# Performance work log

Hardware: AMD Instinct MI355X
Metric: run time of the kernel (lower is better)

Reference implementation:

```python
"""Hybrid decoder layer: macaron SwiGLU FFN pair around a parallel-head-group token mixer.

Each layer, with every sub-layer wrapped in sandwich RMSNorm (pre-norm and post-norm):
  x = x + 1/2 * post(FFN_1(pre(x)))
  x = x + post(W_o [ RWKV7_group(h) ; DiffAttn_group(h) ]),  h = pre(x)
  x = x + 1/2 * post(FFN_2(pre(x)))
The mixing width (D_MODEL) is split into two head groups: 8 RWKV-7 heads (512 ch) and
4 differential-attention heads (512 ch). Both read the same normed input through ONE
combined input projection whose columns are partitioned among the groups; their
outputs are concatenated and mapped back by ONE output projection. Attention is NoPE.
Input x: (BATCH, SEQ, D_MODEL) float32; output: (BATCH, SEQ, D_MODEL).
"""
import math
import jax, jax.numpy as jnp
from jax import lax
import numpy as np

D_MODEL = 1024
BATCH = 4
SEQ = 4096
DEPTH = 1

RWKV_HEADS = 8
RWKV_HEAD = 64
RWKV_W = RWKV_HEADS * RWKV_HEAD
DIFF_HEADS = 4
DIFF_QK = 64
DIFF_V = 2 * DIFF_QK
DIFF_W = DIFF_HEADS * DIFF_V
MIX_W = RWKV_W + DIFF_W
DECAY_LORA = 64
ICLR_LORA = 64
GATE_LORA = 160
RWKV_COLS = [RWKV_W, RWKV_W, RWKV_W, DECAY_LORA, ICLR_LORA, GATE_LORA]
SHIFT_COLS = sum(RWKV_COLS)
DIFF_COLS = [DIFF_HEADS * 2 * DIFF_QK, DIFF_HEADS * 2 * DIFF_QK, DIFF_W]
PROJ_W = SHIFT_COLS + sum(DIFF_COLS)
D_FF = 2816
FFN_RES = 0.5
Q_BLOCK = 128
NORM_EPS = 1e-6
GN_EPS = 64e-5
SUBLN_EPS = 1e-5


def _split(t, widths):
    idx = [int(v) for v in np.cumsum(widths)[:-1]]
    return jnp.split(t, idx, axis=-1)


def rmsnorm(x, g, eps=NORM_EPS):
    xf = x.astype(jnp.float32)
    y = xf * lax.rsqrt(jnp.mean(xf * xf, axis=-1, keepdims=True) + eps)
    return (y * g.astype(jnp.float32)).astype(x.dtype)


def swiglu(x, w_gate, w_up, w_down):
    return (jax.nn.silu(x @ w_gate) * (x @ w_up)) @ w_down


def token_shift(p):
    return jnp.pad(p, ((0, 0), (1, 0), (0, 0)))[:, :-1]


def rwkv7_scan(r, w, k, v, a, b):
    """Generalised delta-rule recurrence, per head (state S: value x key):
    S_t = S_{t-1} diag(w_t) + (S_{t-1} a_t) b_t^T + v_t k_t^T ;  y_t = S_t r_t.
    All inputs (B, T, H, N) float32; returns (B, T, H, N)."""
    B, T, H, N = r.shape

    def step(S, inp):
        r_t, w_t, k_t, v_t, a_t, b_t = inp
        sa = jnp.einsum('bhij,bhj->bhi', S, a_t)
        S = (S * w_t[:, :, None, :] + sa[..., None] * b_t[:, :, None, :]
             + v_t[..., None] * k_t[:, :, None, :])
        y = jnp.einsum('bhij,bhj->bhi', S, r_t)
        return S, y

    S0 = jnp.zeros((B, H, N, N), jnp.float32)
    xs = tuple(jnp.moveaxis(t, 1, 0) for t in (r, w, k, v, a, b))
    _, ys = lax.scan(step, S0, xs)
    return jnp.moveaxis(ys, 0, 1)


def rwkv7_group(p_r, p_k, p_v, p_wd, p_ad, p_gd, w0, w_up, a0, a_up, g_up,
                k_k, k_a, r_k, gn_w, gn_b):
    """RWKV-7 time mixing on its head group. Inputs are already token-shifted projections."""
    B, T, _ = p_r.shape
    H, N = RWKV_HEADS, RWKV_HEAD
    f32 = jnp.float32
    logw = -jax.nn.softplus(-(w0 + jnp.tanh(p_wd) @ w_up)) - 0.5
    decay = jnp.exp(-jnp.exp(logw.astype(f32)))
    iclr = jax.nn.sigmoid(a0 + p_ad @ a_up)
    gate = jax.nn.sigmoid(p_gd) @ g_up
    kk = (p_k * k_k).reshape(B, T, H, N).astype(f32)
    kk = kk * lax.rsqrt(jnp.maximum(jnp.sum(kk * kk, -1, keepdims=True), 1e-24))
    k = p_k * (1.0 + (iclr - 1.0) * k_a)
    hs = lambda t: t.reshape(B, T, H, N).astype(f32)
    r_h, k_h, v_h, a_h = hs(p_r), hs(k), hs(p_v), hs(iclr)
    y = rwkv7_scan(r_h, hs(decay), k_h, v_h, -kk, kk * a_h)
    mu = jnp.mean(y, -1, keepdims=True)
    var = jnp.mean(jnp.square(y - mu), -1, keepdims=True)
    y = (y - mu) * lax.rsqrt(var + GN_EPS)
    y = y * gn_w.reshape(H, N).astype(f32) + gn_b.reshape(H, N).astype(f32)
    y = y + jnp.sum(r_h * k_h * r_k.astype(f32), -1, keepdims=True) * v_h
    y = y.reshape(B, T, RWKV_W)
    return (y * gate.astype(f32)).astype(p_r.dtype)


def diff_attention_group(q, k, v, lam_q1, lam_k1, lam_q2, lam_k2, subln_w, lambda_init):
    """Causal differential attention (NoPE): (softmax(Q1K1^T) - lambda softmax(Q2K2^T)) V,
    per-head RMSNorm, scaled by (1 - lambda_init). Swept over 128-query blocks."""
    B, T, _ = q.shape
    H, D = DIFF_HEADS, DIFF_QK
    f32 = jnp.float32
    nb = T // Q_BLOCK
    qh = q.reshape(B, nb, Q_BLOCK, H, 2, D).transpose(1, 0, 2, 3, 4, 5).astype(f32)
    kh = k.reshape(B, T, H, 2, D).astype(f32)
    vh = v.reshape(B, T, H, DIFF_V).astype(f32)
    lam = (jnp.exp(jnp.sum(lam_q1.astype(f32) * lam_k1.astype(f32)))
           - jnp.exp(jnp.sum(lam_q2.astype(f32) * lam_k2.astype(f32))) + lambda_init)
    scale = D ** -0.5
    key_pos = jnp.arange(T)

    def block(args):
        qi, i = args
        s = jnp.einsum('bqhcd,bkhcd->bhcqk', qi, kh) * scale
        q_pos = i * Q_BLOCK + jnp.arange(Q_BLOCK)
        mask = key_pos[None, :] <= q_pos[:, None]
        s = jnp.where(mask, s, -jnp.inf)
        p = jax.nn.softmax(s, axis=-1)
        pd = p[:, :, 0] - lam * p[:, :, 1]
        return jnp.einsum('bhqk,bkhe->bqhe', pd, vh)

    o = lax.map(block, (qh, jnp.arange(nb)))
    o = jnp.moveaxis(o, 0, 1).reshape(B, T, H, DIFF_V)
    o = o * lax.rsqrt(jnp.mean(o * o, -1, keepdims=True) + SUBLN_EPS) * subln_w.astype(f32)
    o = o * (1.0 - lambda_init)
    return o.reshape(B, T, DIFF_W).astype(q.dtype)


def setup_inputs(seed: int = 0) -> dict:
    key = jax.random.key(seed)
    ks = iter(jax.random.split(key, 48))
    L, D, F = DEPTH, D_MODEL, D_FF
    nrm = lambda shape, s: jax.random.normal(next(ks), shape, jnp.float32) * s
    gain = lambda shape: 1.0 + nrm(shape, 0.02)
    n = jnp.arange(RWKV_W, dtype=jnp.float32) / (RWKV_W - 1)
    decay_speed = -7.0 + 5.0 * n ** 0.85 + 0.5
    return {
        "x": jax.random.normal(next(ks), (BATCH, SEQ, D), jnp.float32),
        "ffn1_pre_g": gain((L, D)),
        "ffn1_post_g": gain((L, D)),
        "ffn1_w_gate": nrm((L, D, F), D ** -0.5),
        "ffn1_w_up": nrm((L, D, F), D ** -0.5),
        "ffn1_w_down": nrm((L, F, D), F ** -0.5),
        "mix_pre_g": gain((L, D)),
        "mix_post_g": gain((L, D)),
        "w_in": nrm((L, D, PROJ_W), D ** -0.5),
        "shift_mu": jax.random.uniform(next(ks), (L, SHIFT_COLS), jnp.float32),
        "w_o": nrm((L, MIX_W, D), MIX_W ** -0.5),
        "rwkv_w0": decay_speed[None, :] + nrm((L, RWKV_W), 0.1),
        "rwkv_w_up": nrm((L, DECAY_LORA, RWKV_W), 0.5 * DECAY_LORA ** -0.5),
        "rwkv_a0": nrm((L, RWKV_W), 0.1),
        "rwkv_a_up": nrm((L, ICLR_LORA, RWKV_W), 0.5 * ICLR_LORA ** -0.5),
        "rwkv_g_up": nrm((L, GATE_LORA, RWKV_W), GATE_LORA ** -0.5),
        "rwkv_k_k": 0.85 + nrm((L, RWKV_W), 0.02),
        "rwkv_k_a": gain((L, RWKV_W)),
        "rwkv_r_k": nrm((L, RWKV_HEADS, RWKV_HEAD), 0.1),
        "rwkv_gn_w": gain((L, RWKV_W)),
        "rwkv_gn_b": nrm((L, RWKV_W), 0.02),
        "diff_lam_q1": nrm((L, DIFF_QK), 0.1),
        "diff_lam_k1": nrm((L, DIFF_QK), 0.1),
        "diff_lam_q2": nrm((L, DIFF_QK), 0.1),
        "diff_lam_k2": nrm((L, DIFF_QK), 0.1),
        "diff_subln_w": gain((L, DIFF_V)),
        "ffn2_pre_g": gain((L, D)),
        "ffn2_post_g": gain((L, D)),
        "ffn2_w_gate": nrm((L, D, F), D ** -0.5),
        "ffn2_w_up": nrm((L, D, F), D ** -0.5),
        "ffn2_w_down": nrm((L, F, D), F ** -0.5),
    }


def reference(x, ffn1_pre_g, ffn1_post_g, ffn1_w_gate, ffn1_w_up, ffn1_w_down,
              mix_pre_g, mix_post_g, w_in, shift_mu, w_o,
              rwkv_w0, rwkv_w_up, rwkv_a0, rwkv_a_up, rwkv_g_up, rwkv_k_k, rwkv_k_a,
              rwkv_r_k, rwkv_gn_w, rwkv_gn_b,
              diff_lam_q1, diff_lam_k1, diff_lam_q2, diff_lam_k2, diff_subln_w,
              ffn2_pre_g, ffn2_post_g, ffn2_w_gate, ffn2_w_up, ffn2_w_down):
    for l in range(DEPTH):
        lambda_init = 0.8 - 0.6 * math.exp(-0.3 * l)
        h = rmsnorm(x, ffn1_pre_g[l])
        x = x + FFN_RES * rmsnorm(swiglu(h, ffn1_w_gate[l], ffn1_w_up[l], ffn1_w_down[l]), ffn1_post_g[l])
        h = rmsnorm(x, mix_pre_g[l])
        p = h @ w_in[l]
        p_rw, p_diff = p[..., :SHIFT_COLS], p[..., SHIFT_COLS:]
        p_rw = p_rw + (token_shift(p_rw) - p_rw) * shift_mu[l]
        p_r, p_k, p_v, p_wd, p_ad, p_gd = _split(p_rw, RWKV_COLS)
        q_d, k_d, v_d = _split(p_diff, DIFF_COLS)
        y_rwkv = rwkv7_group(p_r, p_k, p_v, p_wd, p_ad, p_gd,
                             rwkv_w0[l], rwkv_w_up[l], rwkv_a0[l], rwkv_a_up[l], rwkv_g_up[l],
                             rwkv_k_k[l], rwkv_k_a[l], rwkv_r_k[l], rwkv_gn_w[l], rwkv_gn_b[l])
        y_diff = diff_attention_group(q_d, k_d, v_d, diff_lam_q1[l], diff_lam_k1[l],
                                      diff_lam_q2[l], diff_lam_k2[l], diff_subln_w[l], lambda_init)
        y = jnp.concatenate([y_rwkv, y_diff], axis=-1) @ w_o[l]
        x = x + rmsnorm(y, mix_post_g[l])
        h = rmsnorm(x, ffn2_pre_g[l])
        x = x + FFN_RES * rmsnorm(swiglu(h, ffn2_w_gate[l], ffn2_w_up[l], ffn2_w_down[l]), ffn2_post_g[l])
    return x
```

## Files before the change

### kernel.hip

```cpp
#include <hip/hip_runtime.h>
#include <hip/hip_cooperative_groups.h>
#include <cstdio>
#include <cstdint>
namespace cg = cooperative_groups;
namespace pg8 {
#define PG8_LAS __attribute__((address_space(3)))
typedef unsigned short bf16_t;
typedef short bf16x8 __attribute__((ext_vector_type(8)));
typedef float f32x4 __attribute__((ext_vector_type(4)));
typedef unsigned u32x4 __attribute__((ext_vector_type(4)));
constexpr int BM = 256, BK = 64, HALF = 128, HTB = HALF * BK * 2  , STAGE_BYTES = 8 * HTB, NXCD = 8, WGM = 8;

__host__ __device__ __forceinline__ int lds_byte(int r, int c) { const int st = (r >> 4) * 2 + (c >> 5), rr = r & 15, cc = c & 31, ob = rr * 64 + cc * 2; return st * 1024 + (ob ^ (((ob >> 9) & 1) << 5)); }
__host__ __device__ __forceinline__ void stage_rc(int b, int& R, int& C) { const int st = b / 1024, sb = b % 1024, swz = sb ^ (((sb >> 9) & 1) << 5); R = (st >> 1) * 16 + swz / 64; C = (st & 1) * 32 + (swz % 64) / 2; }
__host__ __device__ __forceinline__ int perm32(int rho) { const int n = rho >> 4, i = rho & 15; return 8 * (i >> 2) + 4 * n + (i & 3); }

struct Unit { int pm, pn; };
struct Gemm { const bf16_t* A; const bf16_t* Bt; int M, N, K; };

struct StaticOrder {
    int nM, nN, nwg, G, c;
    __host__ __device__ void init(int M, int N, int G_, int c_) { nM = M / BM; nN = N / BM; nwg = nM * nN; G = G_; c = c_; }
    __host__ __device__ bool next(int i, Unit& u) const {
        const long L = (long)i * G + c; if (L >= nwg) return false;
        int wgid = (int)L; { const int q = nwg / NXCD, r = nwg % NXCD, xcd = wgid % NXCD, off = wgid / NXCD; wgid = (xcd < r ? xcd * (q + 1) : r * (q + 1) + (xcd - r) * q) + off; }
        const int nig = WGM * nN, gid = wgid / nig, fm = gid * WGM, gsz = (nM - fm) < WGM ? (nM - fm) : WGM;
        u.pm = fm + ((wgid % nig) % gsz); u.pn = (wgid % nig) / gsz; return true;
    }
    __device__ __forceinline__ void a_ready(const Unit&) const {}
    __device__ __forceinline__ void done(const Unit&) const {}
};

__device__ __forceinline__ unsigned cvt_pk_bf16(float lo, float hi) { unsigned r; asm volatile("v_cvt_pk_bf16_f32 %0, %1, %2" : "=v"(r) : "v"(lo), "v"(hi)); return r; }
__device__ __forceinline__ float silu_mul(float g, float u) { return g * __builtin_amdgcn_rcpf(1.0f + __builtin_amdgcn_exp2f(-1.4426950408889634f * g)) * u; }
struct EpiSwiGLU {
    static constexpr bool PERM = true, AFTER_DRAIN = false;
    bf16_t* O; int ldc;
    __device__ __forceinline__ void operator()(const f32x4 (&acc)[2][2][4][2], const Unit& u, int wr, int wc, int fr, int fq) const {
        const int row0 = u.pm * BM + wr * 64 + fr, col0 = u.pn * HALF + wc * 32 + 8 * fq;
#pragma unroll
        for (int ai = 0; ai < 2; ++ai)
#pragma unroll
            for (int m = 0; m < 4; ++m) { bf16_t* rowp = O + (size_t)(row0 + ai * HALF + m * 16) * ldc + col0;
                const f32x4 g0 = acc[ai][0][m][0], g1 = acc[ai][0][m][1], u0 = acc[ai][1][m][0], u1 = acc[ai][1][m][1];
                u32x4 w; w.x = cvt_pk_bf16(silu_mul(g0[0], u0[0]), silu_mul(g0[1], u0[1])); w.y = cvt_pk_bf16(silu_mul(g0[2], u0[2]), silu_mul(g0[3], u0[3]));
                w.z = cvt_pk_bf16(silu_mul(g1[0], u1[0]), silu_mul(g1[1], u1[1])); w.w = cvt_pk_bf16(silu_mul(g1[2], u1[2]), silu_mul(g1[3], u1[3]));
                *(u32x4*)rowp = w; }
    }
};
struct EpiF32 {
    static constexpr bool PERM = false, AFTER_DRAIN = false;
    float* O; int ldc;
    __device__ __forceinline__ void operator()(const f32x4 (&acc)[2][2][4][2], const Unit& u, int wr, int wc, int fr, int fq) const {
        const int row0 = u.pm * BM + wr * 64 + fr, col0 = u.pn * BM + wc * 32 + 4 * fq;
#pragma unroll
        for (int ai = 0; ai < 2; ++ai)
#pragma unroll
            for (int m = 0; m < 4; ++m) { float* rowp = O + (size_t)(row0 + ai * HALF + m * 16) * ldc + col0;
#pragma unroll
                for (int bj = 0; bj < 2; ++bj)
#pragma unroll
                    for (int n = 0; n < 2; ++n) *(f32x4*)(rowp + bj * HALF + n * 16) = acc[ai][bj][m][n]; }
    }
};
struct EpiP {
    static constexpr bool PERM = true, AFTER_DRAIN = false;
    bf16_t* O0; int ld0; bf16_t* O1; int ld1;
    __device__ __forceinline__ void operator()(const f32x4 (&acc)[2][2][4][2], const Unit& u, int wr, int wc, int fr, int fq) const {
        const int row0 = u.pm * BM + wr * 64 + fr; const bool first = u.pn < 8;
        bf16_t* base = first ? O0 : O1; const int ldc = first ? ld0 : ld1; const int col0 = (first ? u.pn : u.pn - 8) * BM + wc * 32 + 8 * fq;
#pragma unroll
        for (int ai = 0; ai < 2; ++ai)
#pragma unroll
            for (int m = 0; m < 4; ++m) { bf16_t* rowp = base + (size_t)(row0 + ai * HALF + m * 16) * ldc + col0;
#pragma unroll
                for (int bj = 0; bj < 2; ++bj) { const f32x4 v0 = acc[ai][bj][m][0], v1 = acc[ai][bj][m][1];
                    u32x4 w; w.x = cvt_pk_bf16(v0[0], v0[1]); w.y = cvt_pk_bf16(v0[2], v0[3]); w.z = cvt_pk_bf16(v1[0], v1[1]); w.w = cvt_pk_bf16(v1[2], v1[3]);
                    *(u32x4*)(rowp + bj * HALF) = w; } }
    }
};

template <class Epi, class Sched, bool ALIGN_EPI = false, bool SP2 = false>
__device__ __forceinline__ void gemm_phase(PG8_LAS unsigned char* lds, const Gemm g, const Sched& S, const Epi& E) {
    const int tid = threadIdx.x, wid = __builtin_amdgcn_readfirstlane(tid >> 6), lane = tid & 63, wr = wid >> 2, wc = wid & 3, fr = lane & 15, fq = lane >> 4;
    const int K = g.K, nt = K / BK;
    unsigned voffA[2], voffB[2];
#pragma unroll
    for (int i = 0; i < 2; ++i) { int R, C; stage_rc(tid * 16 + i * 8192, R, C); const int Rb = Epi::PERM ? ((R & ~31) + perm32(R & 31)) : R;
        voffA[i] = (unsigned)(R * K + C) * 2u; voffB[i] = (unsigned)(Rb * K + C) * 2u; }
    const size_t kstep = (size_t)(BK * 2);
    const size_t hstep = (size_t)HALF * K * 2;
    const size_t tstep = 2 * hstep;
    const unsigned ldsw = (unsigned)wid * 1024u;
    const int aoff = lds_byte(wr * 64 + fr, fq * 8), boff = lds_byte(wc * 32 + fr, fq * 8);
#define PG8_SA(b, h) (((b) * 2 + (h)) * HTB)
#define PG8_SB(b, h) ((4 + (b) * 2 + (h)) * HTB)
#define PG8_STAGE(bufoff, gbase, voff) do { _Pragma("unroll") for (int _i = 0; _i < 2; ++_i) \
        __builtin_amdgcn_global_load_lds((const unsigned*)((const char*)(gbase) + (voff)[_i]), (PG8_LAS unsigned*)(lds + (bufoff) + ldsw + _i * 8192), 16, 0, 0); } while (0)
#define PG8_LDA(dst, b, h) do { _Pragma("unroll") for (int m = 0; m < 4; ++m) _Pragma("unroll") for (int k = 0; k < 2; ++k) dst[m][k] = *(const PG8_LAS bf16x8*)(lds + PG8_SA(b, h) + aoff + m * 2048 + k * 1024); } while (0)
#define PG8_LDB(dst, b, h) do { _Pragma("unroll") for (int n = 0; n < 2; ++n) _Pragma("unroll") for (int k = 0; k < 2; ++k) dst[n][k] = *(const PG8_LAS bf16x8*)(lds + PG8_SB(b, h) + boff + n * 2048 + k * 1024); } while (0)
#define PG8_MMA(ai, bj, At, Bt) do { __builtin_amdgcn_s_setprio(1); _Pragma("unroll") for (int m = 0; m < 4; ++m) _Pragma("unroll") for (int n = 0; n < 2; ++n) _Pragma("unroll") for (int k = 0; k < 2; ++k) \
        acc[ai][bj][m][n] = __builtin_amdgcn_mfma_f32_16x16x32_bf16(Bt[n][k], At[m][k], acc[ai][bj][m][n], 0, 0, 0); __builtin_amdgcn_s_setprio(0); } while (0)
#define PG8_WAIT_V(n) asm volatile("s_waitcnt vmcnt(" #n ")" ::: "memory")
#define PG8_WAIT_L(n) asm volatile("s_waitcnt lgkmcnt(" #n ")" ::: "memory")
#define PG8_BAR __builtin_amdgcn_s_barrier()
#define PG8_SCHED __builtin_amdgcn_sched_barrier(0)
    Unit cur, nxt; int ui = 0;
    if (!S.next(0, cur)) return;
    f32x4 acc[2][2][4][2];
#pragma unroll
    for (int a = 0; a < 2; ++a)
#pragma unroll
        for (int b = 0; b < 2; ++b)
#pragma unroll
            for (int m = 0; m < 4; ++m)
#pragma unroll
                for (int n = 0; n < 2; ++n) acc[a][b][m][n] = (f32x4){0.f, 0.f, 0.f, 0.f};
    bf16x8 At[4][2], B0[2][2], B1[2][2];
    const char* cA = (const char*)g.A + (size_t)cur.pm * tstep; const char* cB = (const char*)g.Bt + (size_t)cur.pn * tstep;
    S.a_ready(cur);
    if constexpr (SP2) {
        PG8_STAGE(PG8_SB(0, 0), cB, voffB); PG8_STAGE(PG8_SB(0, 1), cB + hstep, voffB); PG8_STAGE(PG8_SA(0, 0), cA, voffA); PG8_STAGE(PG8_SA(0, 1), cA + hstep, voffA);
        if (wr == 1) PG8_BAR;
        PG8_WAIT_V(2); PG8_BAR;
        PG8_STAGE(PG8_SB(1, 0), cB + kstep, voffB); PG8_STAGE(PG8_SA(1, 0), cA + kstep, voffA); PG8_STAGE(PG8_SB(1, 1), cB + hstep + kstep, voffB);
        PG8_WAIT_V(6); PG8_BAR;
    } else {
        PG8_STAGE(PG8_SB(0, 0), cB, voffB); PG8_STAGE(PG8_SA(0, 0), cA, voffA); PG8_STAGE(PG8_SB(0, 1), cB + hstep, voffB); PG8_STAGE(PG8_SA(0, 1), cA + hstep, voffA);
        if (wr == 1) PG8_BAR;
        PG8_WAIT_V(4); PG8_BAR;
        PG8_STAGE(PG8_SB(1, 0), cB + kstep, voffB); PG8_STAGE(PG8_SA(1, 0), cA + kstep, voffA); PG8_STAGE(PG8_SB(1, 1), cB + hstep + kstep, voffB);
        PG8_WAIT_V(6); PG8_BAR;
    }
    for (;;) {
        const bool has_next = S.next(ui + 1, nxt);
        const char* nA = has_next ? (const char*)g.A + (size_t)nxt.pm * tstep : cA; const char* nB = has_next ? (const char*)g.Bt + (size_t)nxt.pn * tstep : cB;
        for (int t = 0; t < nt; t += 2) {
            const bool last = (t == nt - 2);
            const char* a1 = cA + (size_t)(t + 1) * kstep;
            const char* a2 = last ? nA : cA + (size_t)(t + 2) * kstep; const char* b2 = last ? nB : cB + (size_t)(t + 2) * kstep;
            const char* a3 = a2 + kstep; const char* b3 = b2 + kstep;
            if (last && has_next) S.a_ready(nxt);
            if constexpr (SP2) {
            PG8_LDB(B0, 0, 0); PG8_LDB(B1, 0, 1); PG8_SCHED; PG8_LDA(At, 0, 0); PG8_STAGE(PG8_SA(1, 1), a1 + hstep, voffA);
            PG8_WAIT_V(8); PG8_WAIT_L(0); PG8_BAR; PG8_MMA(0, 0, At, B0); PG8_MMA(0, 1, At, B1); PG8_BAR; PG8_SCHED;
            PG8_LDA(At, 0, 1); PG8_STAGE(PG8_SB(0, 0), b2, voffB); PG8_STAGE(PG8_SB(0, 1), b2 + hstep, voffB); PG8_STAGE(PG8_SA(0, 0), a2, voffA);
            PG8_WAIT_V(8); PG8_WAIT_L(0); PG8_BAR; PG8_MMA(1, 0, At, B0); PG8_MMA(1, 1, At, B1); PG8_BAR; PG8_SCHED;
            PG8_LDB(B0, 1, 0); PG8_LDB(B1, 1, 1); PG8_SCHED; PG8_LDA(At, 1, 0); PG8_STAGE(PG8_SA(0, 1), a2 + hstep, voffA);
            PG8_WAIT_V(8); PG8_WAIT_L(0); PG8_BAR; PG8_MMA(0, 0, At, B0); PG8_MMA(0, 1, At, B1); PG8_BAR; PG8_SCHED;
            PG8_LDA(At, 1, 1); PG8_STAGE(PG8_SB(1, 0), b3, voffB); PG8_STAGE(PG8_SB(1, 1), b3 + hstep, voffB); PG8_STAGE(PG8_SA(1, 0), a3, voffA);
            PG8_WAIT_V(8); PG8_WAIT_L(0); PG8_BAR; PG8_MMA(1, 0, At, B0); PG8_MMA(1, 1, At, B1); PG8_BAR; PG8_SCHED;
            } else {
            PG8_LDB(B0, 0, 0); PG8_SCHED; PG8_LDA(At, 0, 0); PG8_STAGE(PG8_SA(1, 1), a1 + hstep, voffA);
            PG8_WAIT_L(8); PG8_BAR; PG8_WAIT_L(0); PG8_MMA(0, 0, At, B0); PG8_BAR; PG8_SCHED;
            PG8_LDB(B1, 0, 1); PG8_STAGE(PG8_SB(0, 0), b2, voffB);
            PG8_BAR; PG8_WAIT_L(0); PG8_MMA(0, 1, At, B1); PG8_BAR;
            PG8_LDA(At, 0, 1); PG8_STAGE(PG8_SA(0, 0), a2, voffA);
            PG8_BAR; PG8_WAIT_L(0); PG8_MMA(1, 0, At, B0); PG8_BAR; PG8_SCHED;
            PG8_STAGE(PG8_SB(0, 1), b2 + hstep, voffB);
            PG8_WAIT_V(6); PG8_BAR; PG8_MMA(1, 1, At, B1); PG8_BAR;
            PG8_LDB(B0, 1, 0); PG8_SCHED; PG8_LDA(At, 1, 0); PG8_STAGE(PG8_SA(0, 1), a2 + hstep, voffA);
            PG8_WAIT_L(8); PG8_BAR; PG8_WAIT_L(0); PG8_MMA(0, 0, At, B0); PG8_BAR; PG8_SCHED;
            PG8_LDB(B1, 1, 1); PG8_STAGE(PG8_SB(1, 0), b3, voffB);
            PG8_BAR; PG8_WAIT_L(0); PG8_MMA(0, 1, At, B1); PG8_BAR;
            PG8_LDA(At, 1, 1); PG8_STAGE(PG8_SA(1, 0), a3, voffA);
            PG8_BAR; PG8_WAIT_L(0); PG8_MMA(1, 0, At, B0); PG8_BAR; PG8_SCHED;
            PG8_STAGE(PG8_SB(1, 1), b3 + hstep, voffB);
            PG8_WAIT_V(6); PG8_BAR; PG8_MMA(1, 1, At, B1); PG8_BAR;
            }
        }
        if constexpr (ALIGN_EPI) { if (wr == 0) PG8_BAR; }
        if constexpr (!Epi::AFTER_DRAIN) { E(acc, cur, wr, wc, fr, fq); S.done(cur); }
        if (!has_next) break;
#pragma unroll
        for (int a = 0; a < 2; ++a)
#pragma unroll
            for (int b = 0; b < 2; ++b)
#pragma unroll
                for (int m = 0; m < 4; ++m)
#pragma unroll
                    for (int n = 0; n < 2; ++n) acc[a][b][m][n] = (f32x4){0.f, 0.f, 0.f, 0.f};
        cur = nxt; cA = nA; cB = nB; ++ui;
        if constexpr (ALIGN_EPI) { if (wr == 1) PG8_BAR; }
    }
    PG8_WAIT_V(0);
    if constexpr (!ALIGN_EPI) { if (wr == 0) PG8_BAR; }
    PG8_BAR;
    if constexpr (Epi::AFTER_DRAIN) { E.fused(acc, cur, wr, wc, fr, fq, lds, wid, lane); S.done(cur); }
#undef PG8_SA
#undef PG8_SB
#undef PG8_STAGE
#undef PG8_LDA
#undef PG8_LDB
#undef PG8_MMA
#undef PG8_WAIT_V
#undef PG8_WAIT_L
#undef PG8_BAR
#undef PG8_SCHED
}
}
#include <hip/hip_bf16.h>
#include <cmath>
namespace attn_body {
using bf16=__hip_bfloat16;
using bf16x8=__attribute__((ext_vector_type(8)))short;
using s16x4=__attribute__((ext_vector_type(4)))short;
using f32x16=__attribute__((ext_vector_type(16)))float;
using u32x4=__attribute__((ext_vector_type(4)))unsigned;
constexpr int BATCH=4,NHEAD=16,SEQ=4096,D=64,PD=1536,PO=1024;
constexpr int NW=8,QBLK=32,QB=QBLK*NW,KVBLK=64,NQB=SEQ/QB;
constexpr int ATTN_UNIT_ROWS=QB;
__device__ __forceinline__ int crow(int r,int hi){return (r&3)+8*(r>>2)+4*hi;}
#define SBAR() __builtin_amdgcn_sched_barrier(0)
__device__ __forceinline__ void cmask(f32x16&p0,f32x16&p1,int jb,int qrel,int hi){
  const float NEG=-INFINITY; int kb=64*jb+4*hi;
  #pragma unroll
  for(int r=0;r<16;++r){int kv=kb+(r&3)+8*(r>>2); if(kv>qrel)p0[r]=NEG; if(kv+32>qrel)p1[r]=NEG;}
}

constexpr int NSLOT=3, SLOTB=8192;
constexpr int LDS_K=0, LDS_V=NSLOT*SLOTB, LDS_WS=2*NSLOT*SLOTB, LDS_OST=LDS_WS+NW*64*4, LDS_BYTES=LDS_OST+NW*4096;
constexpr float C2=0.125f*1.4426950408889634f;
__device__ __forceinline__ void glds16(const void*gsrc,unsigned lds_dst){unsigned keep;
  asm volatile("s_mov_b32 %0, m0\n\ts_mov_b32 m0, %2\n\ts_nop 0\n\tglobal_load_lds_dwordx4 %1, off\n\ts_mov_b32 m0, %0":"=&s"(keep):"v"(gsrc),"s"(lds_dst):"memory");}
__device__ __forceinline__ float max3f(float a,float b,float c){float r;asm("v_max3_f32 %0, %1, %2, %3":"=v"(r):"v"(a),"v"(b),"v"(c));return r;}
__device__ __forceinline__ float max2f(float a,float b){float r;asm("v_max_f32_e32 %0, %1, %2":"=v"(r):"v"(a),"v"(b));return r;}
__device__ __forceinline__ float fadd_s(float a,float b){float r;asm("v_add_f32_e32 %0, %1, %2":"=v"(r):"v"(a),"v"(b));return r;}
__device__ __forceinline__ float fsub_s(float a,float b){float r;asm("v_sub_f32_e32 %0, %1, %2":"=v"(r):"v"(a),"v"(b));return r;}
typedef float f32x2_t __attribute__((ext_vector_type(2))); typedef __bf16 bf16x2_t __attribute__((ext_vector_type(2)));
__device__ __forceinline__ unsigned cvtpk_s(float lo,float hi){f32x2_t v={lo,hi};bf16x2_t b=__builtin_convertvector(v,bf16x2_t);return __builtin_bit_cast(unsigned,b);}
#define WAIT_BAR(N) asm volatile("s_waitcnt vmcnt(" #N ") lgkmcnt(0)\n\ts_barrier":::"memory")

__device__ __forceinline__ void qkt(f32x16&p0,f32x16&p1,const char*Kslot,const bf16x8*qr,const f32x16&negm,int r32,int hi){
  const char*kb=Kslot+hi*1024+r32*16;
  #pragma unroll
  for(int d0=0;d0<4;++d0){
    const bf16x8 b0=*reinterpret_cast<const bf16x8*>(kb+d0*2048);
    const bf16x8 b1=*reinterpret_cast<const bf16x8*>(kb+d0*2048+512);
    if(d0==0){p0=__builtin_amdgcn_mfma_f32_32x32x16_bf16(b0,qr[0],negm,0,0,0);p1=__builtin_amdgcn_mfma_f32_32x32x16_bf16(b1,qr[0],negm,0,0,0);}
    else{p0=__builtin_amdgcn_mfma_f32_32x32x16_bf16(b0,qr[d0],p0,0,0,0);p1=__builtin_amdgcn_mfma_f32_32x32x16_bf16(b1,qr[d0],p1,0,0,0);}}
}
typedef __attribute__((address_space(3))) const char* lds_cptr;
typedef short v4i16_t __attribute__((ext_vector_type(4)));
__device__ __forceinline__ void kload8(bf16x8*kf,lds_cptr kp){
  kf[0]=*(const __attribute__((address_space(3))) bf16x8*)(kp);      kf[1]=*(const __attribute__((address_space(3))) bf16x8*)(kp+512);
  kf[2]=*(const __attribute__((address_space(3))) bf16x8*)(kp+2048); kf[3]=*(const __attribute__((address_space(3))) bf16x8*)(kp+2560);
  kf[4]=*(const __attribute__((address_space(3))) bf16x8*)(kp+4096); kf[5]=*(const __attribute__((address_space(3))) bf16x8*)(kp+4608);
  kf[6]=*(const __attribute__((address_space(3))) bf16x8*)(kp+6144); kf[7]=*(const __attribute__((address_space(3))) bf16x8*)(kp+6656);
}
__device__ __forceinline__ void kload2(bf16x8*kf,lds_cptr kp,int j){ kf[2*j]=*(const __attribute__((address_space(3))) bf16x8*)(kp+j*2048); kf[2*j+1]=*(const __attribute__((address_space(3))) bf16x8*)(kp+j*2048+512); }
__device__ __forceinline__ s16x4 vtr(lds_cptr p){ return __builtin_bit_cast(s16x4,__builtin_amdgcn_ds_read_tr16_b64_v4i16((__attribute__((address_space(3))) v4i16_t*)p)); }
__device__ __forceinline__ float rowmax(const f32x16&p0,const f32x16&p1){
  float a=max3f(p0[0],p0[1],p1[0]),b=max3f(p0[2],p0[3],p1[1]);a=max3f(a,p1[2],p1[3]);
  #pragma unroll
  for(int r=4;r<16;r+=4){a=max3f(a,p0[r],p0[r+1]);b=max3f(b,p0[r+2],p0[r+3]);a=max3f(a,p1[r],p1[r+1]);b=max3f(b,p1[r+2],p1[r+3]);}
  const float m=max2f(a,b);
  auto rr=__builtin_amdgcn_permlane32_swap(__float_as_uint(m),__float_as_uint(m),false,false);
  return max2f(__uint_as_float(rr[0]),__uint_as_float(rr[1]));
}
__device__ __forceinline__ void pv(f32x16*o,int vb,bf16x8 pa0,bf16x8 pa1,bf16x8 pa2,bf16x8 pa3){
  #pragma unroll
  for(int d0=0;d0<2;++d0){s16x4 lo[4],hi[4];
    #pragma unroll
    for(int ks=0;ks<4;++ks){
      asm volatile("ds_read_b64_tr_b16 %0,%1 offset:%c2":"=&v"(lo[ks]):"v"(vb),"i"(d0*4096+ks*1024):"memory");
      asm volatile("ds_read_b64_tr_b16 %0,%1 offset:%c2":"=&v"(hi[ks]):"v"(vb),"i"(d0*4096+ks*1024+512):"memory");}
    asm volatile("s_waitcnt lgkmcnt(0)":::"memory");SBAR();
    #define PK(k) (bf16x8){lo[k][0],lo[k][1],lo[k][2],lo[k][3],hi[k][0],hi[k][1],hi[k][2],hi[k][3]}
    o[d0]=__builtin_amdgcn_mfma_f32_32x32x16_bf16(pa0,PK(0),o[d0],0,0,0);
    o[d0]=__builtin_amdgcn_mfma_f32_32x32x16_bf16(pa1,PK(1),o[d0],0,0,0);
    o[d0]=__builtin_amdgcn_mfma_f32_32x32x16_bf16(pa2,PK(2),o[d0],0,0,0);
    o[d0]=__builtin_amdgcn_mfma_f32_32x32x16_bf16(pa3,PK(3),o[d0],0,0,0);
    #undef PK
  }
}

#ifndef ATTN_STORE16
#define ATTN_STORE16(p,v) (*(u32x4*)(p)=(v))
#endif
template<int THRL> __device__ __forceinline__ void attn_unit(int b,int h,int qb,const bf16*Q,const bf16*__restrict__ K,const bf16*__restrict__ V,bf16*O,char*shm){
  const int tid=threadIdx.x,lane=tid&63,r32=lane&31,hi=lane>>5; const int wid=__builtin_amdgcn_readfirstlane(tid>>6);
  const long rowbase=(long)b*SEQ; const int q0=qb*QB;
  const int qcol=(h>>1)*64, kcol=512+(h>>1)*64, vcol=1024+(h>>2)*128+(h&1)*64, ocol=h*64;
  const bf16*Qw=Q+(rowbase+q0+wid*QBLK)*PD+qcol;
  const bf16*Kh=K+rowbase*PD+kcol,*Vh=V+rowbase*PD+vcol;
  const unsigned lds0=(unsigned)(uintptr_t)shm;
  float*wsf=(float*)(shm+LDS_WS)+wid*64;
  const bf16*ksrc=Kh+(long)lane*PD+wid*8;
  const bf16*vsrc=Vh+(long)(16*(wid&3)+(lane>>2))*PD+(wid>>2)*32+(lane&3)*8;
  const unsigned kdst=lds0+LDS_K+wid*1024, vdst=lds0+LDS_V+wid*1024;
  #define DMA_K(t,slot) glds16(ksrc+(long)(t)*KVBLK*PD,(unsigned)__builtin_amdgcn_readfirstlane(kdst+(slot)))
  #define DMA_V(t,slot) glds16(vsrc+(long)(t)*KVBLK*PD,(unsigned)__builtin_amdgcn_readfirstlane(vdst+(slot)))
  const int vb0=(int)(lds0+LDS_V)+((lane>>4)&1)*32+(lane&3)*8+(4*hi+((lane&15)>>2))*64;
  const char*Kbase=shm+LDS_K; bf16x8 kf[8];
  const lds_cptr shm3=(lds_cptr)shm; const lds_cptr kp0=shm3+LDS_K+hi*1024+r32*16; const lds_cptr vp0=shm3+LDS_V+((lane>>4)&1)*32+(lane&3)*8+(4*hi+((lane&15)>>2))*64;
  const int NT=(q0+QB)/KVBLK;
  DMA_K(0,0);DMA_V(0,0);DMA_K(1,SLOTB);
  bf16x8 qr[4];
  #pragma unroll
  for(int d0=0;d0<4;++d0)qr[d0]=*reinterpret_cast<const bf16x8*>(&Qw[(long)r32*PD+d0*16+hi*8]);
  float mhat=0.f,l_reg=0.f;f32x16 o[2];o[0]=f32x16{};o[1]=f32x16{};f32x16 negm=f32x16{};asm volatile("":"+v"(negm));
  const int qrel=wid*QBLK+r32;
  #define CMASK(P0,P1,t) do{int jb_=(t)-(NT-4); if(jb_>=0)cmask(P0,P1,jb_,qrel,hi);}while(0)
  bool resc=false;
  #define START(P0,P1) do{ const float rm=rowmax(P0,P1); resc=false; \
    { const float dl=rm; mhat=fadd_s(mhat,dl); \
      _Pragma("unroll") for(int r=0;r<16;++r){P0[r]=fsub_s(P0[r],dl);P1[r]=fsub_s(P1[r],dl);} \
      _Pragma("unroll") for(int r=0;r<16;++r)negm[r]=-mhat; asm volatile("":"+v"(negm)); } \
    _Pragma("unroll") for(int r=0;r<16;++r)P0[r]=__builtin_amdgcn_exp2f(P0[r]); }while(0)
  #define RESC() do{ if(resc){ asm volatile("s_waitcnt lgkmcnt(0)":::"memory"); \
      _Pragma("unroll") for(int d_=0;d_<2;++d_) _Pragma("unroll") for(int r=0;r<16;++r)o[d_][r]*=wsf[crow(r,hi)]; } }while(0)
  f32x16 pA0,pA1,pB0,pB1;
  int sl_prev=0,sl_cur=0,sl_next=SLOTB;
  #define ROT() do{sl_prev=sl_cur;sl_cur=sl_next;sl_next=(sl_next==(NSLOT-1)*SLOTB)?0:sl_next+SLOTB;}while(0)
  DMA_K(2,2*SLOTB);
  WAIT_BAR(3);
  qkt(pA0,pA1,Kbase,qr,negm,r32,hi);asm volatile("s_nop 15\n\ts_nop 7":"+v"(pA0),"+v"(pA1));CMASK(pA0,pA1,0);
  START(pA0,pA1);
  _Pragma("unroll") for(int r=0;r<16;++r)pA1[r]=__builtin_amdgcn_exp2f(pA1[r]);
  WAIT_BAR(0);
  DMA_K(3,0);DMA_V(1,SLOTB);
  ROT();
  kload8(kf,kp0+sl_cur);
  WAIT_BAR(2);
  s16x4 vlo[8],vhi[8]; u32x4 pw0,pw1,pw2,pw3;
  #define PKW(P,B) cvtpk_s(P[B],P[B+1])
  #define PAF(k) __builtin_bit_cast(bf16x8,pw##k)
  #define VFR(i) (bf16x8){vlo[i][0],vlo[i][1],vlo[i][2],vlo[i][3],vhi[i][0],vhi[i][1],vhi[i][2],vhi[i][3]}
  #define PIN(x) asm volatile("":"+v"(x))
  #define MX3(a,b,c) __builtin_fmaxf(__builtin_fmaxf((a),(b)),(c))
  #define GAPA(MF,A0,A1,A2,A3,W0,W1,PW) do{ MF; sacc+=A0; sacc+=A1; sacc+=A2; sacc+=A3; PIN(sacc); W0; W1; PIN(PW); SBAR(); }while(0)
  #define EX(v) __builtin_amdgcn_exp2f(v)
  #define GAPB(MF,X,B) do{ MF; X[B]=EX(X[B]); X[B+1]=EX(X[B+1]); X[B+2]=EX(X[B+2]); X[B+3]=EX(X[B+3]); PIN(X); SBAR(); }while(0)
  #define VRD(i) do{ vlo[i]=vtr(vp_+(((i)>>2)*4096+((i)&3)*1024)); vhi[i]=vtr(vp_+(((i)>>2)*4096+((i)&3)*1024+512)); }while(0)
  #define KRD(G,j) do{ if(G){ kload2(kf,kp0+sl_next,j); SBAR(); } }while(0)
  #define STEP(C0,C1,P0,P1,t,GK,GV,GL) do{ SBAR(); \
    const lds_cptr vp_=vp0+sl_prev; \
    VRD(0); SBAR(); float sacc=(P0[0]+P0[1]); \
    GAPA(C0=__builtin_amdgcn_mfma_f32_32x32x16_bf16(kf[0],qr[0],negm,0,0,0), P0[2],P0[3],P0[4],P0[5],     pw0[0]=PKW(P0,0), pw0[1]=PKW(P0,2), pw0); \
    VRD(4); SBAR(); GAPA(C1=__builtin_amdgcn_mfma_f32_32x32x16_bf16(kf[1],qr[0],negm,0,0,0), P0[6],P0[7],P0[8],P0[9],     pw0[2]=PKW(P0,4), pw0[3]=PKW(P0,6), pw0); \
    VRD(1); SBAR(); GAPA(C0=__builtin_amdgcn_mfma_f32_32x32x16_bf16(kf[2],qr[1],C0,0,0,0),   P0[10],P0[11],P0[12],P0[13], pw1[0]=PKW(P0,8), pw1[1]=PKW(P0,10), pw1); \
    VRD(5); SBAR(); GAPA(C1=__builtin_amdgcn_mfma_f32_32x32x16_bf16(kf[3],qr[1],C1,0,0,0),   P0[14],P0[15],P1[0],P1[1],   pw1[2]=PKW(P0,12),pw1[3]=PKW(P0,14), pw1); \
    VRD(2); SBAR(); GAPA(C0=__builtin_amdgcn_mfma_f32_32x32x16_bf16(kf[4],qr[2],C0,0,0,0),   P1[2],P1[3],P1[4],P1[5],     pw2[0]=PKW(P1,0), pw2[1]=PKW(P1,2), pw2); \
    VRD(6); SBAR(); GAPA(C1=__builtin_amdgcn_mfma_f32_32x32x16_bf16(kf[5],qr[2],C1,0,0,0),   P1[6],P1[7],P1[8],P1[9],     pw2[2]=PKW(P1,4), pw2[3]=PKW(P1,6), pw2); \
    VRD(3); SBAR(); GAPA(C0=__builtin_amdgcn_mfma_f32_32x32x16_bf16(kf[6],qr[3],C0,0,0,0),   P1[10],P1[11],P1[12],P1[13], pw3[0]=PKW(P1,8), pw3[1]=PKW(P1,10), pw3); \
    VRD(7); SBAR(); GAPA(C1=__builtin_amdgcn_mfma_f32_32x32x16_bf16(kf[7],qr[3],C1,0,0,0),   P1[14],P1[15],0.f,0.f,       pw3[2]=PKW(P1,12),pw3[3]=PKW(P1,14), pw3); \
    l_reg+=sacc; \
    if(GK){DMA_K((t)+3,sl_cur);} if(GV){DMA_V((t)+1,sl_next);} \
    CMASK(C0,C1,t); \
    { float a=MX3(C0[0],C0[1],C1[0]),b=MX3(C0[2],C0[3],C1[1]); a=MX3(a,C1[2],C1[3]); \
      _Pragma("unroll") for(int r=4;r<16;r+=4){a=MX3(a,C0[r],C0[r+1]);b=MX3(b,C0[r+2],C0[r+3]);a=MX3(a,C1[r],C1[r+1]);b=MX3(b,C1[r+2],C1[r+3]);} \
      float rm=__builtin_fmaxf(a,b); { auto rr=__builtin_amdgcn_permlane32_swap(__float_as_uint(rm),__float_as_uint(rm),false,false); rm=__builtin_fmaxf(__uint_as_float(rr[0]),__uint_as_float(rr[1])); } \
      resc=false; \
      if(__builtin_expect(__any(rm>(float)THRL),0)){ const float dl=__builtin_fmaxf(rm,0.f); mhat+=dl; \
        _Pragma("unroll") for(int r=0;r<16;++r){C0[r]-=dl;C1[r]-=dl;} \
        _Pragma("unroll") for(int r=0;r<16;++r)negm[r]=-mhat; asm volatile("":"+v"(negm)); \
        const float f=__builtin_amdgcn_exp2f(-dl); l_reg*=f; if(hi==0)wsf[r32]=f; resc=true; } } \
    SBAR(); \
    GAPB(o[0]=__builtin_amdgcn_mfma_f32_32x32x16_bf16(PAF(0),VFR(0),o[0],0,0,0), C0,0); \
    GAPB(o[1]=__builtin_amdgcn_mfma_f32_32x32x16_bf16(PAF(0),VFR(4),o[1],0,0,0), C0,4); \
    KRD(GL,0); GAPB(o[0]=__builtin_amdgcn_mfma_f32_32x32x16_bf16(PAF(1),VFR(1),o[0],0,0,0), C0,8); \
    KRD(GL,1); GAPB(o[1]=__builtin_amdgcn_mfma_f32_32x32x16_bf16(PAF(1),VFR(5),o[1],0,0,0), C0,12); \
    KRD(GL,2); GAPB(o[0]=__builtin_amdgcn_mfma_f32_32x32x16_bf16(PAF(2),VFR(2),o[0],0,0,0), C1,0); \
    KRD(GL,3); GAPB(o[1]=__builtin_amdgcn_mfma_f32_32x32x16_bf16(PAF(2),VFR(6),o[1],0,0,0), C1,4); \
    GAPB(o[0]=__builtin_amdgcn_mfma_f32_32x32x16_bf16(PAF(3),VFR(3),o[0],0,0,0), C1,8); \
    GAPB(o[1]=__builtin_amdgcn_mfma_f32_32x32x16_bf16(PAF(3),VFR(7),o[1],0,0,0), C1,12); \
    }while(0)
  int t=1;
  #undef CMASK
  #define CMASK(P0,P1,t) do{}while(0)
  for(;t+5<NT;t+=2){
    STEP(pB0,pB1,pA0,pA1,t,true,true,true);     WAIT_BAR(2); RESC(); ROT();
    STEP(pA0,pA1,pB0,pB1,t+1,true,true,true);   WAIT_BAR(2); RESC(); ROT();
  }
  #undef CMASK
  #define CMASK(P0,P1,t) do{int jb_=(t)-(NT-4); if(jb_>=0)cmask(P0,P1,jb_,qrel,hi);}while(0)
  #define ENDW(tt) do{ if((tt)+3<NT){WAIT_BAR(2);} else if((tt)+2<NT){WAIT_BAR(1);} else {WAIT_BAR(0);} }while(0)
  for(;t+1<NT;t+=2){
    STEP(pB0,pB1,pA0,pA1,t,(t+3<NT),(t+1<NT),(t+1<NT));       ENDW(t);   RESC(); ROT();
    STEP(pA0,pA1,pB0,pB1,t+1,(t+4<NT),(t+2<NT),(t+2<NT));     ENDW(t+1); RESC(); ROT();
  }
  STEP(pB0,pB1,pA0,pA1,NT-1,false,false,false); RESC();
  { float sacc=pB0[0]+pB0[1]; _Pragma("unroll") for(int r=2;r<16;++r)sacc+=pB0[r]; _Pragma("unroll") for(int r=0;r<16;++r)sacc+=pB1[r]; l_reg+=sacc;
    pw0=(u32x4){PKW(pB0,0),PKW(pB0,2),PKW(pB0,4),PKW(pB0,6)};pw1=(u32x4){PKW(pB0,8),PKW(pB0,10),PKW(pB0,12),PKW(pB0,14)};pw2=(u32x4){PKW(pB1,0),PKW(pB1,2),PKW(pB1,4),PKW(pB1,6)};pw3=(u32x4){PKW(pB1,8),PKW(pB1,10),PKW(pB1,12),PKW(pB1,14)};
    SBAR(); pv(o,vb0+sl_cur,PAF(0),PAF(1),PAF(2),PAF(3)); }
  #undef PKW
  #undef PAF
  #undef VFR
  #undef PIN
  #undef MX3
  #undef GAPA
  #undef GAPB
  #undef EX
  #undef VRD
  #undef KRD
  #undef STEP
  #undef ENDW
  {auto rr=__builtin_amdgcn_permlane32_swap(__float_as_uint(l_reg),__float_as_uint(l_reg),false,false);l_reg=__uint_as_float(rr[0])+__uint_as_float(rr[1]);}
  if(hi==0)wsf[32+r32]=l_reg;asm volatile("s_waitcnt lgkmcnt(0)":::"memory");
  float rli[16];
  #pragma unroll
  for(int r=0;r<16;++r)rli[r]=__builtin_amdgcn_rcpf(wsf[32+crow(r,hi)]);
  bf16*Ow=O+(rowbase+q0+wid*QBLK)*PO+ocol;
  { bf16*stg=(bf16*)(shm+LDS_OST)+wid*2048;
    #pragma unroll
    for(int r=0;r<16;++r){const int orow=crow(r,hi);
      #pragma unroll
      for(int d0=0;d0<2;++d0)stg[orow*64+d0*32+r32]=__float2bfloat16(o[d0][r]*rli[r]);}
    asm volatile("s_waitcnt lgkmcnt(0)":::"memory");
    #pragma unroll
    for(int i=0;i<4;++i){const int row=i*8+(lane>>3),ch=lane&7; const u32x4 v=*(const u32x4*)(stg+row*64+ch*8); ATTN_STORE16(Ow+(long)row*PO+ch*8,v);} }
  asm volatile("s_waitcnt lgkmcnt(0)\n\ts_barrier":::"memory");
  #undef DMA_K
  #undef DMA_V
  #undef CMASK
  #undef START
  #undef RESC
  #undef ROT
}
constexpr int ATTN_LDS_BYTES=LDS_BYTES;
#undef SBAR
#undef WAIT_BAR
}
constexpr int NWAVES = 8;
constexpr int BATCH = 4, T = 4096, D = 1024, FF = 2816, M = BATCH * T;
constexpr int NGU = 2 * FF;
constexpr int RW_H = 8, RW_N = 64, RW_W = 512;
constexpr int SHIFT_COLS = 1824, PROJ_W = 3360;
constexpr int PRW = 2048, PDF = 1536, NPW = PRW + PDF;
constexpr int CH = 64, NCH = T / CH, NITEM = BATCH * RW_H * NCH;
constexpr float NORM_EPS = 1e-6f, GN_EPS = 64e-5f, SUBLN_EPS = 1e-5f, LAMBDA_INIT = 0.2f;
#ifndef MK_PER_PHASE
#define MK_PER_PHASE 0
#endif
constexpr int N_PHASES = 13;

constexpr size_t MiB = 1u << 20;
constexpr size_t WS_CTL = 0, CTL_ZERO_BYTES = 32768;
constexpr size_t WS_LORA = 1 * MiB;
constexpr size_t WS_WGU1 = 2 * MiB, WS_WD1 = 13 * MiB, WS_WIN = 19 * MiB, WS_WO = 26 * MiB, WS_WGU2 = 28 * MiB, WS_WD2 = 39 * MiB;
constexpr size_t WS_S = 2 * MiB;
constexpr size_t WS_XN = 48 * MiB;
constexpr size_t WS_PT = 48 * MiB, WS_QC = 64 * MiB;
constexpr size_t WS_ACT = 80 * MiB;
constexpr size_t WS_PRW = 80 * MiB, WS_PDF = 144 * MiB;
constexpr size_t WS_O = 80 * MiB, WS_YMIX = 112 * MiB;
constexpr size_t WS_VB = 192 * MiB, WS_G = 208 * MiB, WS_RP = 224 * MiB, WS_Y0 = 240 * MiB;
constexpr size_t WS_Y = 192 * MiB;
constexpr size_t WS_YM = 144 * MiB;
constexpr size_t WS_END = 256 * MiB;
constexpr int CW_QUEUE = 64, CW_BAR = 4096;
constexpr size_t WS_PRM = 65536;

constexpr int ARR = 64 * 72 * 2;
constexpr int L_AT = 0, L_BT = ARR, L_KT = 2 * ARR, L_RT = 3 * ARR, L_ATT = 4 * ARR, L_VT = 5 * ARR, L_BH = 6 * ARR, L_KH = 7 * ARR;
constexpr int L_M = 8 * ARR, L_MT = 9 * ARR, L_TT = 10 * ARR, L_NAK = 11 * ARR, L_NRK = 12 * ARR, L_NRB = 13 * ARR;
constexpr int L_APT = L_AT, L_W1T = L_BT, L_U0T = L_KT;
constexpr int L_XW = L_M, L_XA = L_M + ARR, L_XG = L_M + 2 * ARR;
constexpr int FARR = 64 * 65 * 4;
constexpr int L_WL = L_M, L_AL = L_M + FARR, L_GL = L_M + 2 * FARR;
constexpr int L_GT = 14 * ARR;
constexpr int L_WC = L_GT + 2048;
constexpr int L_MISC = L_WC + 256;
constexpr int LDS_BYTES = 150 * 1024;
static_assert(L_GL + FARR <= L_GT && L_XG + 64 * 168 * 2 <= L_GT && L_MISC + 64 <= LDS_BYTES, "LDS map");
constexpr int L_YL = 0;

#define GAS __attribute__((address_space(1)))
#define LAS __attribute__((address_space(3)))
typedef unsigned short bf16;
typedef unsigned v4u __attribute__((ext_vector_type(4)));
typedef unsigned v2u __attribute__((ext_vector_type(2)));
typedef float f32x4 __attribute__((ext_vector_type(4)));
typedef short bf16x8 __attribute__((ext_vector_type(8)));
#define LDS_WAIT() asm volatile("s_waitcnt lgkmcnt(0)" ::: "memory")
__device__ __forceinline__ unsigned f2bf(float f) { unsigned u = __builtin_bit_cast(unsigned, f); return (u + 0x7fffu + ((u >> 16) & 1u)) >> 16; }
__device__ __forceinline__ unsigned pk2(float lo, float hi) { return f2bf(lo) | (f2bf(hi) << 16); }
__device__ __forceinline__ float bf2f(unsigned short b) { return __builtin_bit_cast(float, (unsigned)b << 16); }
__device__ __forceinline__ float bflo(unsigned w) { return __builtin_bit_cast(float, w << 16); }
__device__ __forceinline__ float bfhi(unsigned w) { return __builtin_bit_cast(float, w & 0xffff0000u); }
__device__ __forceinline__ float wave_sum(float v) {
#pragma unroll
    for (int o = 1; o < 64; o <<= 1) v += __shfl_xor(v, o);
    return v;
}
__device__ __forceinline__ float sigmoidf_(float x) { return 1.0f / (1.0f + __expf(-x)); }

typedef GAS unsigned gu32;
#define RLX_AGENT __ATOMIC_RELAXED, __HIP_MEMORY_SCOPE_AGENT
#define XB_TMO      128
#define XB_XCNT(j)  (256  + 64 * (j))
#define XB_XSUB(j)  (1280 + 64 * (j))
#define XB_XGEN(j)  (2304 + 64 * (j))
#define XB_TOP      3328
#define XB_TOPGEN   3392
#define XCD_BAR_WORDS 3456
#define XB_SPIN_CAP (1u << 18)

__device__ __forceinline__ unsigned xb_ld(unsigned* p)              { return __hip_atomic_load(p, __ATOMIC_RELAXED, __HIP_MEMORY_SCOPE_AGENT); }
__device__ __forceinline__ unsigned xb_add(unsigned* p, unsigned v) { return __hip_atomic_fetch_add(p, v, __ATOMIC_RELAXED, __HIP_MEMORY_SCOPE_AGENT); }
__device__ __forceinline__ unsigned xb_xcc_id() { return (unsigned)__builtin_amdgcn_s_getreg((3 << 11) | 20) & 0xFu; }
#define XB_SPIN(cond, bar) do { unsigned _sp = 0; while (cond) { __builtin_amdgcn_s_sleep(1); \
    if ((++_sp & 255u) == 0u) { if (xb_ld(&(bar)[XB_TMO])) break; if (_sp > XB_SPIN_CAP) { atomicAdd(&(bar)[XB_TMO], 1u); break; } } } } while (0)

struct XcdBarrier {
    unsigned* bar; unsigned x;
    volatile LAS unsigned* st;
};

__device__ __forceinline__ XcdBarrier xcd_barrier_post(unsigned* bar, volatile LAS unsigned* st) {
    XcdBarrier b; b.bar = bar; b.x = xb_xcc_id(); b.st = st;
    if (threadIdx.x == 0) (void)xb_add(&bar[XB_XCNT(b.x)], 1u);
    return b;
}
__device__ __forceinline__ void xcd_barrier_complete(unsigned* bar, unsigned x, unsigned& nloc, unsigned& nx) {
    const unsigned G = gridDim.x * gridDim.y * gridDim.z;
    unsigned sum, cnt, mine, sp = 0u;
    for (;;) {
        sum = 0u; cnt = 0u; mine = 0u;
#pragma unroll
        for (unsigned j = 0; j < 16; ++j) { const unsigned c = xb_ld(&bar[XB_XCNT(j)]); sum += c; cnt += (c > 0u) ? 1u : 0u; mine = (j == x) ? c : mine; }
        if (sum == G) break;
        __builtin_amdgcn_s_sleep(1);
        if ((++sp & 255u) == 0u) { if (xb_ld(&bar[XB_TMO])) break; if (sp > XB_SPIN_CAP) { atomicAdd(&bar[XB_TMO], 1u); break; } }
    }
    nloc = mine > 0u ? mine : 1u; nx = cnt > 0u ? cnt : 1u;
}

__device__ __forceinline__ void xcd_barrier(const XcdBarrier& b) {
    asm volatile("s_waitcnt vmcnt(0)" ::: "memory");
    __syncthreads();
    if (threadIdx.x == 0) {
        unsigned* bar = b.bar;
        __builtin_amdgcn_s_waitcnt(0);
        unsigned nloc = b.st[0], nx = b.st[1];
        if (nloc == 0u) { xcd_barrier_complete(bar, b.x, nloc, nx); b.st[0] = nloc; b.st[1] = nx; }
        const unsigned old = xb_add(&bar[XB_XSUB(b.x)], 1u);
        const unsigned gen = old / nloc;
        if (old + 1u == (gen + 1u) * nloc) {
            __builtin_amdgcn_fence(__ATOMIC_RELEASE, "agent");
            asm volatile("s_waitcnt vmcnt(0)" ::: "memory");
            const unsigned og = xb_add(&bar[XB_TOP], 1u);
            const unsigned tg = og / nx;
            if (og + 1u == (tg + 1u) * nx) xb_add(&bar[XB_TOPGEN], 1u);
            else XB_SPIN(xb_ld(&bar[XB_TOPGEN]) == tg, bar);
            __builtin_amdgcn_fence(__ATOMIC_ACQUIRE, "agent");
            xb_add(&bar[XB_XGEN(b.x)], 1u);
            asm volatile("s_waitcnt vmcnt(0)" ::: "memory");
        } else {
            XB_SPIN(xb_ld(&bar[XB_XGEN(b.x)]) == gen, bar);
            __builtin_amdgcn_fence(__ATOMIC_ACQUIRE, "agent");
            asm volatile("s_waitcnt vmcnt(0)" ::: "memory");
        }
    }
    __syncthreads();
}

struct Args { const float* in[31]; float* out; unsigned char* ws; int ph_lo, ph_hi; };
struct Frame {
    LAS unsigned char* lds;
    unsigned* ctl;
    int tid, lane, wave, vcu, G;
    float* out; unsigned char* ws;
};

__device__ __forceinline__ void p0_transpose_item(const float* W, int K, int N, bf16* WT, int ldk, int drow0, float scale, LAS float* scr, int k0, int n0, int lane) {
#pragma unroll 8
    for (int i = 0; i < 32; ++i) { const int kk = 2 * i + (lane >> 5); scr[kk * 33 + (lane & 31)] = (k0 + kk < K) ? W[(size_t)(k0 + kk) * N + n0 + (lane & 31)] * scale : 0.f; }
    LDS_WAIT(); asm volatile("" ::: "memory");
    const int c = lane & 7;
#pragma unroll
    for (int j = 0; j < 4; ++j) { const int n = (lane >> 3) + 8 * j; const LAS float* s = scr + (8 * c) * 33 + n;
        v4u o; o.x = pk2(s[0 * 33], s[1 * 33]); o.y = pk2(s[2 * 33], s[3 * 33]); o.z = pk2(s[4 * 33], s[5 * 33]); o.w = pk2(s[6 * 33], s[7 * 33]);
        if (k0 + 8 * c < K) *(GAS v4u*)(WT + (size_t)(drow0 + n) * ldk + k0 + 8 * c) = o; }
    LDS_WAIT(); asm volatile("" ::: "memory");
}
template <int MODE> __device__ __forceinline__ void norm_rows(Frame& F, const float* xin, const float* y, const float* g1, float coef, float* xo, const float* g2, bf16* xn) {
    const int gw = F.vcu * NWAVES + F.wave, NGW = F.G * NWAVES;
    f32x4 gg1[4], gg2[4];
#pragma unroll
    for (int j = 0; j < 4; ++j) { if (MODE != 0) gg1[j] = ((const f32x4*)g1)[F.lane + 64 * j]; if (MODE != 2) gg2[j] = ((const f32x4*)g2)[F.lane + 64 * j]; }
    for (int m = gw; m < M; m += NGW) {
        f32x4 v[4];
#pragma unroll
        for (int j = 0; j < 4; ++j) v[j] = ((const f32x4*)(xin + (size_t)m * D))[F.lane + 64 * j];
        if (MODE != 0) {
            f32x4 yy[4]; float s = 0.f;
#pragma unroll
            for (int j = 0; j < 4; ++j) { yy[j] = ((const f32x4*)(y + (size_t)m * D))[F.lane + 64 * j]; s += (yy[j].x * yy[j].x + yy[j].y * yy[j].y) + (yy[j].z * yy[j].z + yy[j].w * yy[j].w); }
            const float rs = coef * __builtin_amdgcn_rsqf(wave_sum(s) * (1.f / D) + NORM_EPS);
#pragma unroll
            for (int j = 0; j < 4; ++j) { v[j] = v[j] + yy[j] * gg1[j] * rs; ((f32x4*)(xo + (size_t)m * D))[F.lane + 64 * j] = v[j]; }
        }
        if (MODE != 2) {
            float s = 0.f;
#pragma unroll
            for (int j = 0; j < 4; ++j) s += (v[j].x * v[j].x + v[j].y * v[j].y) + (v[j].z * v[j].z + v[j].w * v[j].w);
            const float rs = __builtin_amdgcn_rsqf(wave_sum(s) * (1.f / D) + NORM_EPS);
            unsigned long long* o8 = (unsigned long long*)(xn + (size_t)m * D) + F.lane;
#pragma unroll
            for (int j = 0; j < 4; ++j) { const f32x4 o = v[j] * gg2[j] * rs; o8[64 * j] = (unsigned long long)pk2(o.x, o.y) | ((unsigned long long)pk2(o.z, o.w) << 32); }
        }
    }
}
__device__ __forceinline__ void p0_job(const float* W, int K, int N, bf16* WT, int ldk, int kind, LAS float* scr, int r, int lane) {
    const int nblk = N / 32, kb = r / nblk, nb = r % nblk, k0 = 64 * kb, n0 = 32 * nb;
    int drow0 = n0; float scale = 1.f;
    if (kind == 1) drow0 = 256 * (n0 >> 7) + (n0 & 127);
    else if (kind == 2) drow0 = 256 * (n0 >> 7) + 128 + (n0 & 127);
    else if (kind == 3) { if (n0 >= SHIFT_COLS) { drow0 = n0 + (PRW - SHIFT_COLS); if (n0 < SHIFT_COLS + 512) scale = attn_body::C2; } }
    p0_transpose_item(W, K, N, WT, ldk, drow0, scale, scr, k0, n0, lane);
}
__device__ __forceinline__ void p0_prologue(Frame& F, const Args& A) {
    LAS float* scr = (LAS float*)(F.lds + F.wave * 16384);
    const int gw = F.vcu * NWAVES + F.wave, NGW = F.G * NWAVES;
    bf16* lora = (bf16*)(F.ws + WS_LORA);
    constexpr int I_GU = (D / 64) * (FF / 32), I_DN = (FF / 64) * (D / 32), I_IN = (D / 64) * (PROJ_W / 32), I_O = (D / 64) * (D / 32), I_L = 512 / 32, I_G = 3 * (512 / 32);
    constexpr int NITEMS = 4 * I_GU + 2 * I_DN + I_IN + I_O + 2 * I_L + I_G;
    for (int it = gw; it < NITEMS; it += NGW) {
        int r = it;
        if (r < I_GU) { p0_job(A.in[3], D, FF, (bf16*)(F.ws + WS_WGU1), D, 1, scr, r, F.lane); continue; } r -= I_GU;
        if (r < I_GU) { p0_job(A.in[4], D, FF, (bf16*)(F.ws + WS_WGU1), D, 2, scr, r, F.lane); continue; } r -= I_GU;
        if (r < I_DN) { p0_job(A.in[5], FF, D, (bf16*)(F.ws + WS_WD1), FF, 0, scr, r, F.lane); continue; } r -= I_DN;
        if (r < I_IN) { p0_job(A.in[8], D, PROJ_W, (bf16*)(F.ws + WS_WIN), D, 3, scr, r, F.lane); continue; } r -= I_IN;
        if (r < I_O) { p0_job(A.in[10], D, D, (bf16*)(F.ws + WS_WO), D, 0, scr, r, F.lane); continue; } r -= I_O;
        if (r < I_GU) { p0_job(A.in[28], D, FF, (bf16*)(F.ws + WS_WGU2), D, 1, scr, r, F.lane); continue; } r -= I_GU;
        if (r < I_GU) { p0_job(A.in[29], D, FF, (bf16*)(F.ws + WS_WGU2), D, 2, scr, r, F.lane); continue; } r -= I_GU;
        if (r < I_DN) { p0_job(A.in[30], FF, D, (bf16*)(F.ws + WS_WD2), FF, 0, scr, r, F.lane); continue; } r -= I_DN;
        if (r < I_L) { p0_job(A.in[12], 64, 512, lora, 64, 0, scr, r, F.lane); continue; } r -= I_L;
        if (r < I_L) { p0_job(A.in[14], 64, 512, lora + 512 * 64, 64, 0, scr, r, F.lane); continue; } r -= I_L;
        p0_job(A.in[15], 160, 512, lora + 2 * 512 * 64, 160, 0, scr, r, F.lane);
    }
    {
        GAS v4u* z = (GAS v4u*)(F.ws + WS_WIN + (size_t)SHIFT_COLS * D * 2); const int nz = (PRW - SHIFT_COLS) * D * 2 / 16;
        for (int i = (F.vcu * NWAVES + F.wave) * 64 + F.lane; i < nz; i += F.G * NWAVES * 64) z[i] = (v4u){0u, 0u, 0u, 0u};
    }
    {
        float* PRMw = (float*)(F.ws + WS_PRM); const int gt = (F.vcu * NWAVES + F.wave) * 64 + F.lane, GT = F.G * NWAVES * 64;
        for (int i = gt; i < 1824; i += GT) PRMw[0 + i] = A.in[9][i];
        for (int i = gt; i < 512; i += GT) PRMw[2048 + i] = A.in[11][i];
        for (int i = gt; i < 512; i += GT) PRMw[2560 + i] = A.in[13][i];
        for (int i = gt; i < 512; i += GT) PRMw[3072 + i] = A.in[16][i];
        for (int i = gt; i < 512; i += GT) PRMw[3584 + i] = A.in[17][i];
        for (int i = gt; i < 512; i += GT) PRMw[4096 + i] = A.in[18][i];
        for (int i = gt; i < 512; i += GT) PRMw[4608 + i] = A.in[19][i];
        for (int i = gt; i < 512; i += GT) PRMw[5120 + i] = A.in[20][i];
        for (int i = gt; i < 64; i += GT) PRMw[5632 + i] = A.in[21][i];
        for (int i = gt; i < 64; i += GT) PRMw[5696 + i] = A.in[22][i];
        for (int i = gt; i < 64; i += GT) PRMw[5760 + i] = A.in[23][i];
        for (int i = gt; i < 64; i += GT) PRMw[5824 + i] = A.in[24][i];
        for (int i = gt; i < 128; i += GT) PRMw[5888 + i] = A.in[25][i];
        for (int i = gt; i < 1024; i += GT) PRMw[6144 + i] = A.in[2][i];
        for (int i = gt; i < 1024; i += GT) PRMw[7168 + i] = A.in[6][i];
        for (int i = gt; i < 1024; i += GT) PRMw[8192 + i] = A.in[7][i];
        for (int i = gt; i < 1024; i += GT) PRMw[9216 + i] = A.in[26][i];
        for (int i = gt; i < 1024; i += GT) PRMw[10240 + i] = A.in[27][i];
    }
    norm_rows<0>(F, A.in[0], nullptr, nullptr, 0.f, nullptr, A.in[1], (bf16*)(F.ws + WS_XN));
}

__device__ __forceinline__ f32x4 mm_tile(const LAS unsigned char* X, int ldx, int x0, const LAS unsigned char* Y, int ldy, int y0, int ksteps, f32x4 acc, int fr, int fq) {
    const LAS unsigned char* xp = X + (x0 + fr) * ldx + fq * 16; const LAS unsigned char* yp = Y + (y0 + fr) * ldy + fq * 16;
    for (int k = 0; k < ksteps; ++k) { const bf16x8 a = *(const LAS bf16x8*)(xp + k * 64), b = *(const LAS bf16x8*)(yp + k * 64); acc = __builtin_amdgcn_mfma_f32_16x16x32_bf16(a, b, acc, 0, 0, 0); }
    return acc;
}
__device__ __forceinline__ void st4_lds(LAS unsigned char* p, f32x4 v) { v2u w; w.x = pk2(v[0], v[1]); w.y = pk2(v[2], v[3]); *(LAS v2u*)p = w; }
__device__ __forceinline__ void st4_g(bf16* p, f32x4 v) { v2u w; w.x = pk2(v[0], v[1]); w.y = pk2(v[2], v[3]); *(GAS v2u*)p = w; }
__device__ __forceinline__ f32x4 ld4_lds(const LAS unsigned char* p) { const v2u w = *(const LAS v2u*)p; return (f32x4){bflo(w.x), bfhi(w.x), bflo(w.y), bfhi(w.y)}; }
__device__ __forceinline__ f32x4 ld4_g(const bf16* p) { const v2u w = *(const GAS v2u*)p; return (f32x4){bflo(w.x), bfhi(w.x), bflo(w.y), bfhi(w.y)}; }
constexpr int LD = 144;

__device__ __forceinline__ void rwkv_chunk_prep(Frame& F, int item) {
    const float* PRM = (const float*)(F.ws + WS_PRM);
    LAS unsigned char* L = F.lds;
    const int tid = F.tid, lane = F.lane, w = F.wave, fr = lane & 15, fq = lane >> 4;
    const int bh = item / NCH, c = item % NCH, b = bh / RW_H, h = bh % RW_H;
    const int row0 = b * T + c * CH;
    const bf16* P = (const bf16*)(F.ws + WS_PRW);
    const float* mu = (PRM + 0);
    for (int e = tid; e < CH * 288; e += NWAVES * 64) {
        const int t = e / 288, l = e % 288; const size_t off = (size_t)(row0 + t) * PRW + 1536 + l;
        const float cur = bf2f(P[off]); const float prv = (c * CH + t > 0) ? bf2f(P[off - PRW]) : 0.f;
        const float x = cur + (prv - cur) * mu[1536 + l];
        if (l < 64) *(LAS bf16*)(L + L_XW + t * LD + l * 2) = (bf16)f2bf(tanhf(x));
        else if (l < 128) *(LAS bf16*)(L + L_XA + t * LD + (l - 64) * 2) = (bf16)f2bf(x);
        else *(LAS bf16*)(L + L_XG + t * 336 + (l - 128) * 2) = (bf16)f2bf(sigmoidf_(x));
    }
    __syncthreads();
    {
        const bf16* lora = (const bf16*)(F.ws + WS_LORA);
        f32x4 aw[2], aa[2], ag[2];
#pragma unroll
        for (int q = 0; q < 2; ++q) { const int tw = 2 * w + q, m0 = 16 * (tw >> 2), n0 = 16 * (tw & 3);
            aw[q] = (f32x4){0.f, 0.f, 0.f, 0.f}; aa[q] = aw[q]; ag[q] = aw[q];
            const bf16* wrow = lora + (size_t)(h * 64 + n0 + fr) * 64 + fq * 8; const bf16* arow = wrow + 512 * 64; const bf16* grow = lora + 2 * 512 * 64 + (size_t)(h * 64 + n0 + fr) * 160 + fq * 8;
#pragma unroll
            for (int k = 0; k < 2; ++k) { const bf16x8 xa = *(const LAS bf16x8*)(L + L_XW + (m0 + fr) * LD + fq * 16 + k * 64); const bf16x8 wb = *(const GAS bf16x8*)(wrow + k * 32);
                aw[q] = __builtin_amdgcn_mfma_f32_16x16x32_bf16(xa, wb, aw[q], 0, 0, 0);
                const bf16x8 xb = *(const LAS bf16x8*)(L + L_XA + (m0 + fr) * LD + fq * 16 + k * 64); const bf16x8 ab = *(const GAS bf16x8*)(arow + k * 32);
                aa[q] = __builtin_amdgcn_mfma_f32_16x16x32_bf16(xb, ab, aa[q], 0, 0, 0); }
#pragma unroll
            for (int k = 0; k < 5; ++k) { const bf16x8 xg = *(const LAS bf16x8*)(L + L_XG + (m0 + fr) * 336 + fq * 16 + k * 64); const bf16x8 gb = *(const GAS bf16x8*)(grow + k * 32);
                ag[q] = __builtin_amdgcn_mfma_f32_16x16x32_bf16(xg, gb, ag[q], 0, 0, 0); }
        }
        __syncthreads();
#pragma unroll
        for (int q = 0; q < 2; ++q) { const int tw = 2 * w + q, m0 = 16 * (tw >> 2), n0 = 16 * (tw & 3);
#pragma unroll
            for (int v = 0; v < 4; ++v) { const int t = m0 + 4 * fq + v, ch = n0 + fr;
                *(LAS float*)(L + L_WL + (t * 65 + ch) * 4) = aw[q][v]; *(LAS float*)(L + L_AL + (t * 65 + ch) * 4) = aa[q][v]; *(LAS float*)(L + L_GL + (t * 65 + ch) * 4) = ag[q][v]; } }
        __syncthreads();
    }
    {
        const int ch = lane, gc = h * 64 + ch;
        const float mur = mu[gc], muk = mu[512 + gc], muv = mu[1024 + gc];
        const float w0 = (PRM + 2048)[gc], a0 = (PRM + 2560)[gc], k_k = (PRM + 3072)[gc], k_a = (PRM + 3584)[gc], r_k = (PRM + 4096)[gc];
        float rr[8], kp[8], vv[8], aa[8], bb[8], ld[8];
        const int tb = 8 * w;
        float pr, pk, pv;
        { const bool has = (c * CH + tb > 0); const size_t offp = (size_t)(row0 + tb - 1) * PRW + gc;
          pr = has ? bf2f(P[offp]) : 0.f; pk = has ? bf2f(P[offp + 512]) : 0.f; pv = has ? bf2f(P[offp + 1024]) : 0.f; }
        bf16* VBp = (bf16*)(F.ws + WS_VB) + (size_t)item * 4096; bf16* Gp = (bf16*)(F.ws + WS_G) + (size_t)item * 4096;
        float run = 0.f;
#pragma unroll
        for (int tt = 0; tt < 8; ++tt) { const int t = tb + tt; const size_t off = (size_t)(row0 + t) * PRW + gc;
            const float cr = bf2f(P[off]), ck = bf2f(P[off + 512]), cv = bf2f(P[off + 1024]);
            const float r = cr + (pr - cr) * mur, k = ck + (pk - ck) * muk, v = cv + (pv - cv) * muv; pr = cr; pk = ck; pv = cv;
            const float wl = *(const LAS float*)(L + L_WL + (t * 65 + ch) * 4), al = *(const LAS float*)(L + L_AL + (t * 65 + ch) * 4), gl = *(const LAS float*)(L + L_GL + (t * 65 + ch) * 4);
            const float z = -(w0 + wl); const float sp = fmaxf(z, 0.f) + log1pf(__expf(-fabsf(z)));
            const float lgd = -__expf(-sp - 0.5f);
            const float ic = sigmoidf_(a0 + al);
            const float kkv = k * k_k; const float ss = wave_sum(kkv * kkv); const float kn = kkv * __builtin_amdgcn_rsqf(fmaxf(ss, 1e-24f));
            const float kq = k * (1.f + (ic - 1.f) * k_a);
            const float bonus = wave_sum(r * kq * r_k);
            rr[tt] = r; kp[tt] = kq; vv[tt] = v; aa[tt] = -kn; bb[tt] = kn * ic; run += lgd; ld[tt] = run;
            VBp[t * 64 + ch] = (bf16)f2bf(bonus * v); Gp[t * 64 + ch] = (bf16)f2bf(gl);
        }
        *(LAS float*)(L + L_GT + (w * 64 + ch) * 4) = run;
        __syncthreads();
        float offs = 0.f, tot = 0.f;
#pragma unroll
        for (int g = 0; g < 8; ++g) { const float x = *(const LAS float*)(L + L_GT + (g * 64 + ch) * 4); if (g < w) offs += x; tot += x; }
        if (w == 0) *(LAS float*)(L + L_WC + ch * 4) = __expf(tot);
        unsigned patt[4], pvt[4], pbh[4], pkh[4];
        float prevcl = offs;
#pragma unroll
        for (int tt = 0; tt < 8; ++tt) { const int t = tb + tt; const float cl = offs + ld[tt];
            const float e_in = __expf(cl), e_ex = __expf(prevcl), e_inv = __expf(-cl), e_hat = __expf(tot - cl); prevcl = cl;
            const float At = aa[tt] * e_ex, Bt = bb[tt] * e_inv, Kt = kp[tt] * e_inv, Rt = rr[tt] * e_in, Bh = bb[tt] * e_hat, Kh = kp[tt] * e_hat;
            *(LAS bf16*)(L + L_AT + t * LD + ch * 2) = (bf16)f2bf(At); *(LAS bf16*)(L + L_BT + t * LD + ch * 2) = (bf16)f2bf(Bt);
            *(LAS bf16*)(L + L_KT + t * LD + ch * 2) = (bf16)f2bf(Kt); *(LAS bf16*)(L + L_RT + t * LD + ch * 2) = (bf16)f2bf(Rt);
            const unsigned sh = (tt & 1) * 16;
            if (!(tt & 1)) { patt[tt >> 1] = 0u; pvt[tt >> 1] = 0u; pbh[tt >> 1] = 0u; pkh[tt >> 1] = 0u; }
            patt[tt >> 1] |= f2bf(At) << sh; pvt[tt >> 1] |= f2bf(vv[tt]) << sh; pbh[tt >> 1] |= f2bf(Bh) << sh; pkh[tt >> 1] |= f2bf(Kh) << sh;
        }
        *(LAS v4u*)(L + L_ATT + ch * LD + tb * 2) = (v4u){patt[0], patt[1], patt[2], patt[3]};
        *(LAS v4u*)(L + L_VT + ch * LD + tb * 2) = (v4u){pvt[0], pvt[1], pvt[2], pvt[3]};
        *(LAS v4u*)(L + L_BH + ch * LD + tb * 2) = (v4u){pbh[0], pbh[1], pbh[2], pbh[3]};
        *(LAS v4u*)(L + L_KH + ch * LD + tb * 2) = (v4u){pkh[0], pkh[1], pkh[2], pkh[3]};
        __syncthreads();
    }
    const f32x4 Z4 = (f32x4){0.f, 0.f, 0.f, 0.f};
#pragma unroll
    for (int q = 0; q < 2; ++q) { const int tw = 2 * w + q, p0 = 16 * (tw >> 2), q0 = 16 * (tw & 3);
        f32x4 m = mm_tile(L + L_AT, LD, q0, L + L_BT, LD, p0, 2, Z4, fr, fq);
        f32x4 mt = mm_tile(L + L_BT, LD, q0, L + L_AT, LD, p0, 2, Z4, fr, fq);
        f32x4 nak = mm_tile(L + L_KT, LD, q0, L + L_AT, LD, p0, 2, Z4, fr, fq);
        f32x4 nrk = mm_tile(L + L_KT, LD, q0, L + L_RT, LD, p0, 2, Z4, fr, fq);
        f32x4 nrb = mm_tile(L + L_BT, LD, q0, L + L_RT, LD, p0, 2, Z4, fr, fq);
        f32x4 tt;
        const int p = p0 + fr;
#pragma unroll
        for (int v = 0; v < 4; ++v) { const int qq = q0 + 4 * fq + v;
            if (!(p < qq)) m[v] = 0.f;
            if (!(qq < p)) { mt[v] = 0.f; nak[v] = 0.f; }
            if (!(qq <= p)) { nrk[v] = 0.f; nrb[v] = 0.f; }
            tt[v] = (p == qq) ? 1.f : 0.f; }
        const int o = p * LD + (q0 + 4 * fq) * 2;
        st4_lds(L + L_M + o, m); st4_lds(L + L_MT + o, mt); st4_lds(L + L_NAK + o, nak); st4_lds(L + L_NRK + o, nrk); st4_lds(L + L_NRB + o, nrb); st4_lds(L + L_TT + o, tt);
    }
    __syncthreads();
    for (int it = 0; it < 6; ++it) {
        f32x4 tn[2], mn[2], mtn[2];
#pragma unroll
        for (int q = 0; q < 2; ++q) { const int tw = 2 * w + q, p0 = 16 * (tw >> 2), q0 = 16 * (tw & 3); const int o = (p0 + fr) * LD + (q0 + 4 * fq) * 2;
            tn[q] = mm_tile(L + L_M, LD, q0, L + L_TT, LD, p0, 2, ld4_lds(L + L_TT + o), fr, fq);
            if (it < 5) { mn[q] = mm_tile(L + L_MT, LD, q0, L + L_M, LD, p0, 2, Z4, fr, fq);
                          mtn[q] = mm_tile(L + L_M, LD, q0, L + L_MT, LD, p0, 2, Z4, fr, fq); }
        }
        __syncthreads();
#pragma unroll
        for (int q = 0; q < 2; ++q) { const int tw = 2 * w + q, p0 = 16 * (tw >> 2), q0 = 16 * (tw & 3); const int o = (p0 + fr) * LD + (q0 + 4 * fq) * 2;
            st4_lds(L + L_TT + o, tn[q]); if (it < 5) { st4_lds(L + L_M + o, mn[q]); st4_lds(L + L_MT + o, mtn[q]); } }
        __syncthreads();
    }
#pragma unroll
    for (int q = 0; q < 2; ++q) { const int tw = 2 * w + q, p0 = 16 * (tw >> 2), q0 = 16 * (tw & 3); const int o = (p0 + fr) * LD + (q0 + 4 * fq) * 2;
        const f32x4 ap = mm_tile(L + L_TT, LD, q0, L + L_ATT, LD, p0, 2, Z4, fr, fq);
        const f32x4 w1 = mm_tile(L + L_NAK, LD, q0, L + L_VT, LD, p0, 2, Z4, fr, fq);
        st4_lds(L + L_APT + o, ap); st4_lds(L + L_W1T + o, w1); }
    __syncthreads();
    {
        bf16* RPp = (bf16*)(F.ws + WS_RP) + (size_t)item * 4096; bf16* PTp = (bf16*)(F.ws + WS_PT) + (size_t)item * 4096;
#pragma unroll
        for (int q = 0; q < 2; ++q) { const int tw = 2 * w + q, p0 = 16 * (tw >> 2), q0 = 16 * (tw & 3); const int p = p0 + fr; const int o = p * LD + (q0 + 4 * fq) * 2;
            const f32x4 u0 = mm_tile(L + L_TT, LD, q0, L + L_W1T, LD, p0, 2, Z4, fr, fq);
            const f32x4 rp = mm_tile(L + L_APT, LD, q0, L + L_NRB, LD, p0, 2, ld4_lds(L + L_RT + o), fr, fq);
            f32x4 pt = mm_tile(L + L_APT, LD, q0, L + L_BH, LD, p0, 2, Z4, fr, fq);
            const float wc = *(const LAS float*)(L + L_WC + p * 4);
#pragma unroll
            for (int v = 0; v < 4; ++v) if (p == q0 + 4 * fq + v) pt[v] += wc;
            st4_lds(L + L_U0T + o, u0);
            st4_g(RPp + p * 64 + q0 + 4 * fq, rp); st4_g(PTp + p * 64 + q0 + 4 * fq, pt); }
    }
    __syncthreads();
    {
        bf16* Y0p = (bf16*)(F.ws + WS_Y0) + (size_t)item * 4096; bf16* QCp = (bf16*)(F.ws + WS_QC) + (size_t)item * 4096;
#pragma unroll
        for (int q = 0; q < 2; ++q) { const int tw = 2 * w + q, p0 = 16 * (tw >> 2), q0 = 16 * (tw & 3); const int p = p0 + fr;
            f32x4 y0 = mm_tile(L + L_VT, LD, q0, L + L_NRK, LD, p0, 2, Z4, fr, fq);
            y0 = mm_tile(L + L_U0T, LD, q0, L + L_NRB, LD, p0, 2, y0, fr, fq);
            f32x4 qc = mm_tile(L + L_KH, LD, q0, L + L_VT, LD, p0, 2, Z4, fr, fq);
            qc = mm_tile(L + L_BH, LD, q0, L + L_U0T, LD, p0, 2, qc, fr, fq);
            st4_g(Y0p + p * 64 + q0 + 4 * fq, y0); st4_g(QCp + p * 64 + q0 + 4 * fq, qc); }
    }
    __syncthreads();
}
__device__ __forceinline__ void rwkv_state_scan(Frame& F, int bh) {
    LAS unsigned char* L = F.lds;
    const int lane = F.lane, w = F.wave, fr = lane & 15, fq = lane >> 4;
    const bf16* PT = (const bf16*)(F.ws + WS_PT) + (size_t)bh * NCH * 4096; const bf16* QC = (const bf16*)(F.ws + WS_QC) + (size_t)bh * NCH * 4096;
    bf16* S = (bf16*)(F.ws + WS_S) + (size_t)bh * NCH * 4096;
    f32x4 acc[2]; acc[0] = (f32x4){0.f, 0.f, 0.f, 0.f}; acc[1] = acc[0];
    for (int c = 0; c < NCH; ++c) {
        bf16x8 pf[2][2]; f32x4 qi[2];
#pragma unroll
        for (int q = 0; q < 2; ++q) { const int tw = 2 * w + q, p0 = 16 * (tw >> 2), q0 = 16 * (tw & 3);
            const int o = (p0 + fr) * 64 + q0 + 4 * fq;
            st4_g(S + (size_t)c * 4096 + o, acc[q]);
            st4_lds(L + (c & 1) * ARR + (p0 + fr) * LD + (q0 + 4 * fq) * 2, acc[q]);
            pf[q][0] = *(const GAS bf16x8*)(PT + (size_t)c * 4096 + (q0 + fr) * 64 + fq * 8); pf[q][1] = *(const GAS bf16x8*)(PT + (size_t)c * 4096 + (q0 + fr) * 64 + 32 + fq * 8);
            qi[q] = ld4_g(QC + (size_t)c * 4096 + o); }
        __syncthreads();
#pragma unroll
        for (int q = 0; q < 2; ++q) { const int tw = 2 * w + q, p0 = 16 * (tw >> 2);
            const LAS unsigned char* sp = L + (c & 1) * ARR + (p0 + fr) * LD + fq * 16;
            const bf16x8 s0 = *(const LAS bf16x8*)sp, s1 = *(const LAS bf16x8*)(sp + 64);
            f32x4 a = qi[q];
            a = __builtin_amdgcn_mfma_f32_16x16x32_bf16(pf[q][0], s0, a, 0, 0, 0);
            a = __builtin_amdgcn_mfma_f32_16x16x32_bf16(pf[q][1], s1, a, 0, 0, 0);
            acc[q] = a; }
    }
    __syncthreads();
}
__device__ __forceinline__ void rwkv_chunk_out(Frame& F, int item) {
    const float* PRM = (const float*)(F.ws + WS_PRM);
    LAS unsigned char* L = F.lds;
    const int lane = F.lane, w = F.wave, fr = lane & 15, fq = lane >> 4;
    const int bh = item / NCH, c = item % NCH, b = bh / RW_H, h = bh % RW_H; const int row0 = b * T + c * CH;
    const bf16* S = (const bf16*)(F.ws + WS_S) + (size_t)item * 4096; const bf16* RP = (const bf16*)(F.ws + WS_RP) + (size_t)item * 4096; const bf16* Y0 = (const bf16*)(F.ws + WS_Y0) + (size_t)item * 4096;
#pragma unroll
    for (int q = 0; q < 2; ++q) { const int tw = 2 * w + q, p0 = 16 * (tw >> 2), q0 = 16 * (tw & 3);
        f32x4 a = ld4_g(Y0 + (p0 + fr) * 64 + q0 + 4 * fq);
#pragma unroll
        for (int k = 0; k < 2; ++k) { const bf16x8 sf = *(const GAS bf16x8*)(S + (q0 + fr) * 64 + k * 32 + fq * 8), rf = *(const GAS bf16x8*)(RP + (p0 + fr) * 64 + k * 32 + fq * 8);
            a = __builtin_amdgcn_mfma_f32_16x16x32_bf16(sf, rf, a, 0, 0, 0); }
#pragma unroll
        for (int v = 0; v < 4; ++v) *(LAS float*)(L + L_YL + ((p0 + fr) * 65 + q0 + 4 * fq + v) * 4) = a[v];
    }
    __syncthreads();
    {
        const int ch = lane, gc = h * 64 + ch; const float gw = (PRM + 4608)[gc], gb = (PRM + 5120)[gc];
        const bf16* VB = (const bf16*)(F.ws + WS_VB) + (size_t)item * 4096; const bf16* G = (const bf16*)(F.ws + WS_G) + (size_t)item * 4096;
        bf16* YM = (bf16*)(F.ws + WS_YMIX);
#pragma unroll
        for (int tt = 0; tt < 8; ++tt) { const int t = 8 * w + tt;
            const float y = *(const LAS float*)(L + L_YL + (t * 65 + ch) * 4);
            const float mean = wave_sum(y) * (1.f / 64.f); const float d = y - mean; const float var = wave_sum(d * d) * (1.f / 64.f);
            const float yn = d * __builtin_amdgcn_rsqf(var + GN_EPS) * gw + gb;
            const float o = (yn + bf2f(VB[t * 64 + ch])) * bf2f(G[t * 64 + ch]);
            YM[(size_t)(row0 + t) * D + gc] = (bf16)f2bf(o); }
    }
    __syncthreads();
}
__device__ __forceinline__ void diff_post_rows(Frame& F) {
    const float* PRM = (const float*)(F.ws + WS_PRM);
    const int lane = F.lane; const int gw = F.vcu * NWAVES + F.wave, NGW = F.G * NWAVES;
    const float l1 = wave_sum((PRM + 5632)[lane] * (PRM + 5696)[lane]), l2 = wave_sum((PRM + 5760)[lane] * (PRM + 5824)[lane]);
    const float lam = __expf(l1) - __expf(l2) + LAMBDA_INIT;
    const int e0 = 2 * lane, vh = e0 >> 6, d = e0 & 63;
    const float sw0 = (PRM + 5888)[e0] * (1.f - LAMBDA_INIT), sw1 = (PRM + 5888)[e0 + 1] * (1.f - LAMBDA_INIT);
    const bf16* O = (const bf16*)(F.ws + WS_O); bf16* YM = (bf16*)(F.ws + WS_YMIX);
    for (int m = gw; m < M; m += NGW) {
#pragma unroll
        for (int hd = 0; hd < 4; ++hd) {
            const unsigned w1 = *(const GAS unsigned*)(O + (size_t)m * 1024 + (hd * 4 + vh) * 64 + d), w2 = *(const GAS unsigned*)(O + (size_t)m * 1024 + (hd * 4 + 2 + vh) * 64 + d);
            const float o0 = bflo(w1) - lam * bflo(w2), o1 = bfhi(w1) - lam * bfhi(w2);
            const float rs = __builtin_amdgcn_rsqf(wave_sum(o0 * o0 + o1 * o1) * (1.f / 128.f) + SUBLN_EPS);
            *(GAS unsigned*)(YM + (size_t)m * D + 512 + hd * 128 + e0) = pk2(o0 * rs * sw0, o1 * rs * sw1);
        }
    }
}
__global__ void __launch_bounds__(NWAVES * 64, 2) hybrid_fwd(const Args A) {
    extern __shared__ __attribute__((aligned(16))) unsigned char lds[];
    Frame F;
    F.lds = (LAS unsigned char*)lds;
    F.tid = threadIdx.x; F.lane = F.tid & 63; F.wave = __builtin_amdgcn_readfirstlane(F.tid >> 6);
    F.G = gridDim.x; { const int bx = blockIdx.x; F.vcu = (F.G % 8 == 0) ? (bx % 8) * (F.G / 8) + bx / 8 : bx; }
    F.ws = A.ws; F.ctl = (unsigned*)(A.ws + WS_CTL); F.out = A.out;
    const int lo = A.ph_lo, hi = A.ph_hi;
    cg::grid_group grid = cg::this_grid();
    volatile LAS unsigned* MISC = (volatile LAS unsigned*)(F.lds + L_MISC);
    if (F.tid < 16) MISC[F.tid] = 0u;
    __syncthreads();
    XcdBarrier bar; bar.bar = F.ctl + CW_BAR; bar.x = 0; bar.st = nullptr;
    if (hi - lo > 1) bar = xcd_barrier_post(F.ctl + CW_BAR, MISC + 8);
    const float* PRM = (const float*)(F.ws + WS_PRM);
#define IN(k) (lo <= (k) && (k) < hi)
#define SEAM(k) do { if (IN(k) && IN((k) + 1)) { if ((k) == 0) grid.sync(); else xcd_barrier(bar); } } while (0)
    bf16* XN = (bf16*)(F.ws + WS_XN); bf16* ACT = (bf16*)(F.ws + WS_ACT); float* Y = (float*)(F.ws + WS_Y); float* YMo = (float*)(F.ws + WS_YM);

    if (IN(0)) { p0_prologue(F, A); } SEAM(0);
    if (IN(1)) { pg8::Gemm g{XN, (const bf16*)(F.ws + WS_WGU1), M, NGU, D}; pg8::StaticOrder S; S.init(M, NGU, F.G, (int)blockIdx.x);
        pg8::EpiSwiGLU E{ACT, FF}; pg8::gemm_phase<pg8::EpiSwiGLU, pg8::StaticOrder, true, true>(F.lds, g, S, E); } SEAM(1);
    if (IN(2)) { pg8::Gemm g{ACT, (const bf16*)(F.ws + WS_WD1), M, D, FF}; pg8::StaticOrder S; S.init(M, D, F.G, (int)blockIdx.x);
        pg8::EpiF32 E{Y, D}; pg8::gemm_phase<pg8::EpiF32, pg8::StaticOrder, true, true>(F.lds, g, S, E); } SEAM(2);
    if (IN(3)) { norm_rows<1>(F, A.in[0], Y, PRM + 6144, 0.5f, F.out, PRM + 7168, XN); } SEAM(3);
    if (IN(4)) { pg8::Gemm g{XN, (const bf16*)(F.ws + WS_WIN), M, NPW, D}; pg8::StaticOrder S; S.init(M, NPW, F.G, (int)blockIdx.x);
        pg8::EpiP E{(bf16*)(F.ws + WS_PRW), PRW, (bf16*)(F.ws + WS_PDF), PDF}; pg8::gemm_phase<pg8::EpiP, pg8::StaticOrder, true, true>(F.lds, g, S, E); } SEAM(4);
    if (IN(5)) { for (int it = F.vcu; it < NITEM; it += F.G) rwkv_chunk_prep(F, it); } SEAM(5);
    if (IN(6)) {
        if (F.vcu < BATCH * RW_H) rwkv_state_scan(F, F.vcu);
        LAS unsigned* misc = (LAS unsigned*)(F.lds + L_MISC);
        const attn_body::bf16* Pd = (const attn_body::bf16*)(F.ws + WS_PDF);
        for (;;) {
            if (F.tid == 0) misc[0] = atomicAdd(F.ctl + CW_QUEUE, 1u);
            __syncthreads(); const unsigned idx = misc[0]; __syncthreads();
            if (idx >= 1024u) break;
            const int qb = 15 - (int)(idx >> 6), bhv = (int)(idx & 63u);
            attn_body::attn_unit<8>(bhv >> 4, bhv & 15, qb, Pd, Pd, Pd, (attn_body::bf16*)(F.ws + WS_O), (char*)lds);
        }
    } SEAM(6);
    if (IN(7)) { for (int it = F.vcu; it < NITEM; it += F.G) rwkv_chunk_out(F, it); diff_post_rows(F); } SEAM(7);
    if (IN(8)) { pg8::Gemm g{(const bf16*)(F.ws + WS_YMIX), (const bf16*)(F.ws + WS_WO), M, D, D}; pg8::StaticOrder S; S.init(M, D, F.G, (int)blockIdx.x);
        pg8::EpiF32 E{YMo, D}; pg8::gemm_phase<pg8::EpiF32, pg8::StaticOrder, true, true>(F.lds, g, S, E); } SEAM(8);
    if (IN(9)) { norm_rows<1>(F, F.out, YMo, PRM + 8192, 1.0f, F.out, PRM + 9216, XN); } SEAM(9);
    if (IN(10)) { pg8::Gemm g{XN, (const bf16*)(F.ws + WS_WGU2), M, NGU, D}; pg8::StaticOrder S; S.init(M, NGU, F.G, (int)blockIdx.x);
        pg8::EpiSwiGLU E{ACT, FF}; pg8::gemm_phase<pg8::EpiSwiGLU, pg8::StaticOrder, true, true>(F.lds, g, S, E); } SEAM(10);
    if (IN(11)) { pg8::Gemm g{ACT, (const bf16*)(F.ws + WS_WD2), M, D, FF}; pg8::StaticOrder S; S.init(M, D, F.G, (int)blockIdx.x);
        pg8::EpiF32 E{Y, D}; pg8::gemm_phase<pg8::EpiF32, pg8::StaticOrder, true, true>(F.lds, g, S, E); } SEAM(11);
    if (IN(12)) { norm_rows<2>(F, F.out, Y, PRM + 10240, 0.5f, F.out, nullptr, nullptr); }
#undef IN
#undef SEAM
}

extern "C" void kernel_launch(void* const* d_in, const int* in_sizes, int n_in, void* d_out, int out_size, void* d_ws, size_t ws_size, hipStream_t stream) {
    static int grid = 0;
    if (grid == 0) {
        if (n_in != 31 || in_sizes[0] != M * D || out_size != M * D || ws_size < WS_END) { fprintf(stderr, "kernel_launch: unexpected shapes (n_in %d, in0 %d, out %d, ws %zu); nothing launched\n", n_in, n_in > 0 ? in_sizes[0] : -1, out_size, ws_size); grid = -1; return; }
        int dev = 0, cus = 0, per_cu = 0;
        if (hipGetDevice(&dev) != hipSuccess || hipDeviceGetAttribute(&cus, hipDeviceAttributeMultiprocessorCount, dev) != hipSuccess) { grid = -1; return; }
        if (hipFuncSetAttribute((const void*)hybrid_fwd, hipFuncAttributeMaxDynamicSharedMemorySize, LDS_BYTES) != hipSuccess) { fprintf(stderr, "kernel_launch: hipFuncSetAttribute failed\n"); grid = -1; return; }
        if (hipOccupancyMaxActiveBlocksPerMultiprocessor(&per_cu, (const void*)hybrid_fwd, NWAVES * 64, LDS_BYTES) != hipSuccess || per_cu < 1) { fprintf(stderr, "kernel_launch: occupancy query reports %d workgroups per CU\n", per_cu); per_cu = 1; }
        (void)hipGetLastError();
        grid = cus;
    }
    if (grid < 0) return;
    (void)hipMemsetAsync((char*)d_ws + WS_CTL, 0, CTL_ZERO_BYTES, stream);
    Args a{};
    for (int i = 0; i < 31; ++i) a.in[i] = (const float*)d_in[i];
    a.out = (float*)d_out; a.ws = (unsigned char*)d_ws;
#if MK_PER_PHASE
    for (int p = 0; p < N_PHASES; ++p) { a.ph_lo = p; a.ph_hi = p + 1; hipLaunchKernelGGL(hybrid_fwd, dim3(grid), dim3(NWAVES * 64), LDS_BYTES, stream, a); }
#else
    a.ph_lo = 0; a.ph_hi = N_PHASES;
    void* kargs[] = {&a};
    const hipError_t e = hipLaunchCooperativeKernel((const void*)hybrid_fwd, dim3(grid), dim3(NWAVES * 64), kargs, LDS_BYTES, stream);
    if (e != hipSuccess) fprintf(stderr, "kernel_launch: cooperative launch failed: %s (grid %d)\n", hipGetErrorString(e), grid);
#endif
}
```

Measured before the change: 1.467 ms.

## Fuse post-norm, residual and next pre-norm into down-projection GEMM epilogues

The separate row-norm phases after the FFN down-projections and the output projection are folded into their GEMM epilogues. Each 256x256 tile computes partial row sums of squares, exchanges them with the other column tiles of the same row panel through global scratch and an atomic counter spin, then applies the post-norm, the residual add and the next pre-norm in place. This drops three grid-wide barriers and the extra passes over the fp32 intermediate. Several unrelated micro-optimisations ride along: vectorised loads in the RWKV chunk prep, DPP/permlane wave reductions, fast-math softplus and tanh, a v_mbcnt-based lane id, and REP debug loops. The risks are spin-wait stalls when not all tiles of a row panel are resident at once, and slightly lower accuracy from the fast transcendentals.

```diff
diff --git a/kernel.hip b/kernel.hip
--- a/kernel.hip
+++ b/kernel.hip
@@ -3,6 +3,7 @@
 #include <cstdio>
 #include <cstdint>
 namespace cg = cooperative_groups;
+__device__ __forceinline__ int lane_id_asm() { int l; asm volatile("v_mbcnt_lo_u32_b32 %0, -1, 0\n\tv_mbcnt_hi_u32_b32 %0, -1, %0" : "=v"(l)); return l; }
 namespace pg8 {
 #define PG8_LAS __attribute__((address_space(3)))
 typedef unsigned short bf16_t;
@@ -80,9 +81,122 @@
     }
 };
 
+struct PanelRms {
+    float* xbuf;
+    unsigned* cnt;
+    float eps;
+    __device__ __forceinline__ void run(const f32x4 (&v)[2][2][4][2], const Unit& u, int wr, int wc, int fr, int fq, PG8_LAS unsigned char* lds, int wid, int lane) const {
+        PG8_LAS float* P = (PG8_LAS float*)lds;
+        PG8_LAS float* S = (PG8_LAS float*)(lds + 8192);
+#pragma unroll
+        for (int ai = 0; ai < 2; ++ai)
+#pragma unroll
+            for (int m = 0; m < 4; ++m) {
+                float s = 0.f;
+#pragma unroll
+                for (int bj = 0; bj < 2; ++bj)
+#pragma unroll
+                    for (int n = 0; n < 2; ++n) { const f32x4 x = v[ai][bj][m][n]; s += (x[0] * x[0] + x[1] * x[1]) + (x[2] * x[2] + x[3] * x[3]); }
+                s += __shfl_xor(s, 16); s += __shfl_xor(s, 32);
+                if (fq == 0) P[(ai * HALF + wr * 64 + m * 16 + fr) * 4 + wc] = s;
+            }
+        asm volatile("s_waitcnt lgkmcnt(0)" ::: "memory"); __builtin_amdgcn_s_barrier(); asm volatile("" ::: "memory");
+        const int row = wid * 32 + (lane & 31);
+        if (lane < 32) {
+            const float t = (P[row * 4 + 0] + P[row * 4 + 1]) + (P[row * 4 + 2] + P[row * 4 + 3]);
+            __hip_atomic_store(xbuf + ((size_t)(u.pm * BM + row) * 4 + u.pn), t, __ATOMIC_RELAXED, __HIP_MEMORY_SCOPE_AGENT);
+        }
+        asm volatile("s_waitcnt vmcnt(0)" ::: "memory");
+        if (lane == 0) __hip_atomic_fetch_add(cnt + 64 * u.pm, 1u, __ATOMIC_RELAXED, __HIP_MEMORY_SCOPE_AGENT);
+        if (wid == 0) {
+            unsigned spins = 0;
+            for (;;) {
+                if ((unsigned)__builtin_amdgcn_readfirstlane(__hip_atomic_load(cnt + 64 * u.pm, __ATOMIC_RELAXED, __HIP_MEMORY_SCOPE_AGENT)) >= 32u) break;
+                if (++spins > (1u << 22)) break;
+                __builtin_amdgcn_s_sleep(2);
+            }
+            __builtin_amdgcn_fence(__ATOMIC_ACQUIRE, "agent");
+        }
+        asm volatile("s_waitcnt vmcnt(0) lgkmcnt(0)" ::: "memory"); __builtin_amdgcn_s_barrier(); asm volatile("" ::: "memory");
+        if (lane < 32) {
+            const float* slot = xbuf + (size_t)(u.pm * BM + row) * 4; float q = 0.f;
+#pragma unroll
+            for (int t = 0; t < 4; ++t) q += __hip_atomic_load(slot + t, __ATOMIC_RELAXED, __HIP_MEMORY_SCOPE_AGENT);
+            S[row] = __builtin_amdgcn_rsqf(q * (1.0f / 1024.0f) + eps);
+        }
+        asm volatile("s_waitcnt lgkmcnt(0)" ::: "memory"); __builtin_amdgcn_s_barrier(); asm volatile("" ::: "memory");
+    }
+};
+struct EpiRmsRes {
+    static constexpr bool PERM = false, AFTER_DRAIN = true;
+    const float* base; float* out; int ldc; const float* g1; float coef; PanelRms st;
+    __device__ __forceinline__ void fused(f32x4 (&acc)[2][2][4][2], const Unit& u, int wr, int wc, int fr, int fq, PG8_LAS unsigned char* lds, int wid, int lane) const {
+        const PG8_LAS float* S = (const PG8_LAS float*)(lds + 8192);
+        const int col0 = u.pn * BM + wc * 32 + 4 * fq;
+        st.run(acc, u, wr, wc, fr, fq, lds, wid, lane);
+        f32x4 gv[2][2];
+#pragma unroll
+        for (int bj = 0; bj < 2; ++bj)
+#pragma unroll
+            for (int n = 0; n < 2; ++n) gv[bj][n] = *(const f32x4*)(g1 + col0 + bj * HALF + n * 16) * coef;
+#pragma unroll
+        for (int ai = 0; ai < 2; ++ai)
+#pragma unroll
+            for (int m = 0; m < 4; ++m) { const int r = ai * HALF + wr * 64 + m * 16 + fr; const float rs = S[r]; const size_t off = (size_t)(u.pm * BM + r) * ldc + col0;
+#pragma unroll
+                for (int bj = 0; bj < 2; ++bj)
+#pragma unroll
+                    for (int n = 0; n < 2; ++n) { const f32x4 bs = *(const f32x4*)(base + off + bj * HALF + n * 16); *(f32x4*)(out + off + bj * HALF + n * 16) = bs + acc[ai][bj][m][n] * gv[bj][n] * rs; }
+                if (m & 1) asm volatile("" ::: "memory"); }
+    }
+};
+struct EpiRmsResRms {
+    static constexpr bool PERM = false, AFTER_DRAIN = true;
+    const float* base; float* out; bf16_t* xn; int ldc; const float* g1; float coef; const float* g2; PanelRms st1, st2;
+    __device__ __forceinline__ void fused(f32x4 (&acc)[2][2][4][2], const Unit& u, int wr, int wc, int fr, int fq, PG8_LAS unsigned char* lds, int wid, int lane) const {
+        typedef unsigned u32x2v __attribute__((ext_vector_type(2)));
+        const PG8_LAS float* S = (const PG8_LAS float*)(lds + 8192);
+        const int col0 = u.pn * BM + wc * 32 + 4 * fq;
+        st1.run(acc, u, wr, wc, fr, fq, lds, wid, lane);
+        {
+            f32x4 gv[2][2];
+#pragma unroll
+            for (int bj = 0; bj < 2; ++bj)
+#pragma unroll
+                for (int n = 0; n < 2; ++n) gv[bj][n] = *(const f32x4*)(g1 + col0 + bj * HALF + n * 16) * coef;
+#pragma unroll
+            for (int ai = 0; ai < 2; ++ai)
+#pragma unroll
+                for (int m = 0; m < 4; ++m) { const int r = ai * HALF + wr * 64 + m * 16 + fr; const float rs = S[r]; const size_t off = (size_t)(u.pm * BM + r) * ldc + col0;
+#pragma unroll
+                    for (int bj = 0; bj < 2; ++bj)
+#pragma unroll
+                        for (int n = 0; n < 2; ++n) { const f32x4 bs = *(const f32x4*)(base + off + bj * HALF + n * 16); acc[ai][bj][m][n] = bs + acc[ai][bj][m][n] * gv[bj][n] * rs; }
+                    asm volatile("" : "+v"(acc[ai][0][m][0]), "+v"(acc[ai][0][m][1]), "+v"(acc[ai][1][m][0]), "+v"(acc[ai][1][m][1]));
+                    if (m & 1) asm volatile("" ::: "memory"); }
+        }
+        st2.run(acc, u, wr, wc, fr, fq, lds, wid, lane);
+        f32x4 gv[2][2];
+#pragma unroll
+        for (int bj = 0; bj < 2; ++bj)
+#pragma unroll
+            for (int n = 0; n < 2; ++n) gv[bj][n] = *(const f32x4*)(g2 + col0 + bj * HALF + n * 16);
+#pragma unroll
+        for (int ai = 0; ai < 2; ++ai)
+#pragma unroll
+            for (int m = 0; m < 4; ++m) { const int r = ai * HALF + wr * 64 + m * 16 + fr; const float rs = S[r]; const size_t off = (size_t)(u.pm * BM + r) * ldc + col0;
+#pragma unroll
+                for (int bj = 0; bj < 2; ++bj)
+#pragma unroll
+                    for (int n = 0; n < 2; ++n) { const f32x4 x1 = acc[ai][bj][m][n]; *(f32x4*)(out + off + bj * HALF + n * 16) = x1;
+                        const f32x4 o = x1 * gv[bj][n] * rs; u32x2v w; w.x = cvt_pk_bf16(o[0], o[1]); w.y = cvt_pk_bf16(o[2], o[3]); *(u32x2v*)(xn + off + bj * HALF + n * 16) = w; }
+                asm volatile("" ::: "memory"); }
+    }
+};
+
 template <class Epi, class Sched, bool ALIGN_EPI = false, bool SP2 = false>
-__device__ __forceinline__ void gemm_phase(PG8_LAS unsigned char* lds, const Gemm g, const Sched& S, const Epi& E) {
-    const int tid = threadIdx.x, wid = __builtin_amdgcn_readfirstlane(tid >> 6), lane = tid & 63, wr = wid >> 2, wc = wid & 3, fr = lane & 15, fq = lane >> 4;
+__device__ __forceinline__ void gemm_phase(PG8_LAS unsigned char* lds, const Gemm g, const Sched& S, const Epi& E, const int wid) {
+    const int lane = lane_id_asm(), tid = wid * 64 + lane, wr = wid >> 2, wc = wid & 3, fr = lane & 15, fq = lane >> 4;
     const int K = g.K, nt = K / BK;
     unsigned voffA[2], voffB[2];
 #pragma unroll
@@ -278,8 +392,8 @@
 #ifndef ATTN_STORE16
 #define ATTN_STORE16(p,v) (*(u32x4*)(p)=(v))
 #endif
-template<int THRL> __device__ __forceinline__ void attn_unit(int b,int h,int qb,const bf16*Q,const bf16*__restrict__ K,const bf16*__restrict__ V,bf16*O,char*shm){
-  const int tid=threadIdx.x,lane=tid&63,r32=lane&31,hi=lane>>5; const int wid=__builtin_amdgcn_readfirstlane(tid>>6);
+template<int THRL> __device__ __forceinline__ void attn_unit(int b,int h,int qb,const bf16*Q,const bf16*__restrict__ K,const bf16*__restrict__ V,bf16*O,char*shm,const int wid){
+  const int lane=lane_id_asm(),tid=wid*64+lane,r32=lane&31,hi=lane>>5;
   const long rowbase=(long)b*SEQ; const int q0=qb*QB;
   const int qcol=(h>>1)*64, kcol=512+(h>>1)*64, vcol=1024+(h>>2)*128+(h&1)*64, ocol=h*64;
   const bf16*Qw=Q+(rowbase+q0+wid*QBLK)*PD+qcol;
@@ -434,9 +548,21 @@
 #define MK_PER_PHASE 0
 #endif
 constexpr int N_PHASES = 13;
+#ifndef REP0
+#define REP0 1
+#endif
+#ifndef REP5
+#define REP5 1
+#endif
+#ifndef REP6
+#define REP6 1
+#endif
+#ifndef REP7
+#define REP7 1
+#endif
 
 constexpr size_t MiB = 1u << 20;
-constexpr size_t WS_CTL = 0, CTL_ZERO_BYTES = 32768;
+constexpr size_t WS_CTL = 0, CTL_ZERO_BYTES = 262144;
 constexpr size_t WS_LORA = 1 * MiB;
 constexpr size_t WS_WGU1 = 2 * MiB, WS_WD1 = 13 * MiB, WS_WIN = 19 * MiB, WS_WO = 26 * MiB, WS_WGU2 = 28 * MiB, WS_WD2 = 39 * MiB;
 constexpr size_t WS_S = 2 * MiB;
@@ -448,6 +574,8 @@
 constexpr size_t WS_VB = 192 * MiB, WS_G = 208 * MiB, WS_RP = 224 * MiB, WS_Y0 = 240 * MiB;
 constexpr size_t WS_Y = 192 * MiB;
 constexpr size_t WS_YM = 144 * MiB;
+constexpr size_t WS_X = 45 * MiB;
+constexpr int CW_SEAM = 32768, SEAM_BANK = 64 * 64;
 constexpr size_t WS_END = 256 * MiB;
 constexpr int CW_QUEUE = 64, CW_BAR = 4096;
 constexpr size_t WS_PRM = 65536;
@@ -479,9 +607,18 @@
 __device__ __forceinline__ float bf2f(unsigned short b) { return __builtin_bit_cast(float, (unsigned)b << 16); }
 __device__ __forceinline__ float bflo(unsigned w) { return __builtin_bit_cast(float, w << 16); }
 __device__ __forceinline__ float bfhi(unsigned w) { return __builtin_bit_cast(float, w & 0xffff0000u); }
+__device__ __forceinline__ float dpp_add(float v, const int ctrl_sel) {
+    const int x = __builtin_bit_cast(int, v); int y;
+    if (ctrl_sel == 0) y = __builtin_amdgcn_update_dpp(0, x, 0xB1, 0xF, 0xF, true);
+    else if (ctrl_sel == 1) y = __builtin_amdgcn_update_dpp(0, x, 0x4E, 0xF, 0xF, true);
+    else if (ctrl_sel == 2) y = __builtin_amdgcn_update_dpp(0, x, 0x141, 0xF, 0xF, true);
+    else y = __builtin_amdgcn_update_dpp(0, x, 0x140, 0xF, 0xF, true);
+    return v + __builtin_bit_cast(float, y);
+}
 __device__ __forceinline__ float wave_sum(float v) {
-#pragma unroll
-    for (int o = 1; o < 64; o <<= 1) v += __shfl_xor(v, o);
+    v = dpp_add(v, 0); v = dpp_add(v, 1); v = dpp_add(v, 2); v = dpp_add(v, 3);
+    { auto rr = __builtin_amdgcn_permlane16_swap(__float_as_uint(v), __float_as_uint(v), false, false); v = __uint_as_float(rr[0]) + __uint_as_float(rr[1]); }
+    { auto rr = __builtin_amdgcn_permlane32_swap(__float_as_uint(v), __float_as_uint(v), false, false); v = __uint_as_float(rr[0]) + __uint_as_float(rr[1]); }
     return v;
 }
 __device__ __forceinline__ float sigmoidf_(float x) { return 1.0f / (1.0f + __expf(-x)); }
@@ -508,9 +645,9 @@
     volatile LAS unsigned* st;
 };
 
-__device__ __forceinline__ XcdBarrier xcd_barrier_post(unsigned* bar, volatile LAS unsigned* st) {
+__device__ __forceinline__ XcdBarrier xcd_barrier_post(unsigned* bar, volatile LAS unsigned* st, const int wid) {
     XcdBarrier b; b.bar = bar; b.x = xb_xcc_id(); b.st = st;
-    if (threadIdx.x == 0) (void)xb_add(&bar[XB_XCNT(b.x)], 1u);
+    if (wid == 0 && lane_id_asm() == 0) (void)xb_add(&bar[XB_XCNT(b.x)], 1u);
     return b;
 }
 __device__ __forceinline__ void xcd_barrier_complete(unsigned* bar, unsigned x, unsigned& nloc, unsigned& nx) {
@@ -527,10 +664,10 @@
     nloc = mine > 0u ? mine : 1u; nx = cnt > 0u ? cnt : 1u;
 }
 
-__device__ __forceinline__ void xcd_barrier(const XcdBarrier& b) {
+__device__ __forceinline__ void xcd_barrier(const XcdBarrier& b, const int wid) {
     asm volatile("s_waitcnt vmcnt(0)" ::: "memory");
     __syncthreads();
-    if (threadIdx.x == 0) {
+    if (wid == 0 && lane_id_asm() == 0) {
         unsigned* bar = b.bar;
         __builtin_amdgcn_s_waitcnt(0);
         unsigned nloc = b.st[0], nx = b.st[1];
@@ -678,13 +815,31 @@
     const int row0 = b * T + c * CH;
     const bf16* P = (const bf16*)(F.ws + WS_PRW);
     const float* mu = (PRM + 0);
-    for (int e = tid; e < CH * 288; e += NWAVES * 64) {
-        const int t = e / 288, l = e % 288; const size_t off = (size_t)(row0 + t) * PRW + 1536 + l;
-        const float cur = bf2f(P[off]); const float prv = (c * CH + t > 0) ? bf2f(P[off - PRW]) : 0.f;
-        const float x = cur + (prv - cur) * mu[1536 + l];
-        if (l < 64) *(LAS bf16*)(L + L_XW + t * LD + l * 2) = (bf16)f2bf(tanhf(x));
-        else if (l < 128) *(LAS bf16*)(L + L_XA + t * LD + (l - 64) * 2) = (bf16)f2bf(x);
-        else *(LAS bf16*)(L + L_XG + t * 336 + (l - 128) * 2) = (bf16)f2bf(sigmoidf_(x));
+    {
+        v4u cur[5], prv[5];
+#pragma unroll
+        for (int i = 0; i < 5; ++i) { const int qd = tid + 512 * i; const int t = qd / 36, l0 = 8 * (qd % 36);
+            cur[i] = (v4u){0u, 0u, 0u, 0u}; prv[i] = cur[i];
+            if (qd < CH * 36) { const size_t off = (size_t)(row0 + t) * PRW + 1536 + l0; cur[i] = *(const GAS v4u*)(P + off); if (c * CH + t > 0) prv[i] = *(const GAS v4u*)(P + off - PRW); } }
+#pragma unroll
+        for (int i = 0; i < 5; ++i) { const int qd = tid + 512 * i; const int t = qd / 36, l0 = 8 * (qd % 36);
+            if (qd < CH * 36) {
+                const f32x4 m0 = *(const f32x4*)(mu + 1536 + l0), m1 = *(const f32x4*)(mu + 1536 + l0 + 4);
+                float x[8];
+#pragma unroll
+                for (int e = 0; e < 4; ++e) { const unsigned cw = cur[i][e], pw = prv[i][e]; const float c0 = bflo(cw), c1 = bfhi(cw), p0 = bflo(pw), p1 = bfhi(pw);
+                    const float ma = (e < 2) ? m0[2 * e] : m1[2 * e - 4], mb = (e < 2) ? m0[2 * e + 1] : m1[2 * e - 3];
+                    x[2 * e] = c0 + (p0 - c0) * ma; x[2 * e + 1] = c1 + (p1 - c1) * mb; }
+                LAS unsigned char* dst;
+                if (l0 < 64) { dst = L + L_XW + t * LD + l0 * 2;
+#pragma unroll
+                    for (int e = 0; e < 8; ++e) x[e] = 1.f - 2.f * __builtin_amdgcn_rcpf(1.f + __expf(2.f * x[e])); }
+                else if (l0 < 128) { dst = L + L_XA + t * LD + (l0 - 64) * 2; }
+                else { dst = L + L_XG + t * 336 + (l0 - 128) * 2;
+#pragma unroll
+                    for (int e = 0; e < 8; ++e) x[e] = __builtin_amdgcn_rcpf(1.f + __expf(-x[e])); }
+                *(LAS v4u*)dst = (v4u){pk2(x[0], x[1]), pk2(x[2], x[3]), pk2(x[4], x[5]), pk2(x[6], x[7])};
+            } }
     }
     __syncthreads();
     {
@@ -720,14 +875,17 @@
         float pr, pk, pv;
         { const bool has = (c * CH + tb > 0); const size_t offp = (size_t)(row0 + tb - 1) * PRW + gc;
           pr = has ? bf2f(P[offp]) : 0.f; pk = has ? bf2f(P[offp + 512]) : 0.f; pv = has ? bf2f(P[offp + 1024]) : 0.f; }
+        bf16 raw[8][3];
+#pragma unroll
+        for (int tt = 0; tt < 8; ++tt) { const size_t off = (size_t)(row0 + tb + tt) * PRW + gc; raw[tt][0] = P[off]; raw[tt][1] = P[off + 512]; raw[tt][2] = P[off + 1024]; }
         bf16* VBp = (bf16*)(F.ws + WS_VB) + (size_t)item * 4096; bf16* Gp = (bf16*)(F.ws + WS_G) + (size_t)item * 4096;
         float run = 0.f;
 #pragma unroll
-        for (int tt = 0; tt < 8; ++tt) { const int t = tb + tt; const size_t off = (size_t)(row0 + t) * PRW + gc;
-            const float cr = bf2f(P[off]), ck = bf2f(P[off + 512]), cv = bf2f(P[off + 1024]);
+        for (int tt = 0; tt < 8; ++tt) { const int t = tb + tt;
+            const float cr = bf2f(raw[tt][0]), ck = bf2f(raw[tt][1]), cv = bf2f(raw[tt][2]);
             const float r = cr + (pr - cr) * mur, k = ck + (pk - ck) * muk, v = cv + (pv - cv) * muv; pr = cr; pk = ck; pv = cv;
             const float wl = *(const LAS float*)(L + L_WL + (t * 65 + ch) * 4), al = *(const LAS float*)(L + L_AL + (t * 65 + ch) * 4), gl = *(const LAS float*)(L + L_GL + (t * 65 + ch) * 4);
-            const float z = -(w0 + wl); const float sp = fmaxf(z, 0.f) + log1pf(__expf(-fabsf(z)));
+            const float z = -(w0 + wl); const float sp = fmaxf(z, 0.f) + __logf(1.f + __expf(-fabsf(z)));
             const float lgd = -__expf(-sp - 0.5f);
             const float ic = sigmoidf_(a0 + al);
             const float kkv = k * k_k; const float ss = wave_sum(kkv * kkv); const float kn = kkv * __builtin_amdgcn_rsqf(fmaxf(ss, 1e-24f));
@@ -905,7 +1063,7 @@
     extern __shared__ __attribute__((aligned(16))) unsigned char lds[];
     Frame F;
     F.lds = (LAS unsigned char*)lds;
-    F.tid = threadIdx.x; F.lane = F.tid & 63; F.wave = __builtin_amdgcn_readfirstlane(F.tid >> 6);
+    F.wave = __builtin_amdgcn_readfirstlane((int)threadIdx.x >> 6); F.lane = lane_id_asm(); F.tid = F.wave * 64 + F.lane;
     F.G = gridDim.x; { const int bx = blockIdx.x; F.vcu = (F.G % 8 == 0) ? (bx % 8) * (F.G / 8) + bx / 8 : bx; }
     F.ws = A.ws; F.ctl = (unsigned*)(A.ws + WS_CTL); F.out = A.out;
     const int lo = A.ph_lo, hi = A.ph_hi;
@@ -914,42 +1072,45 @@
     if (F.tid < 16) MISC[F.tid] = 0u;
     __syncthreads();
     XcdBarrier bar; bar.bar = F.ctl + CW_BAR; bar.x = 0; bar.st = nullptr;
-    if (hi - lo > 1) bar = xcd_barrier_post(F.ctl + CW_BAR, MISC + 8);
+    if (hi - lo > 1) bar = xcd_barrier_post(F.ctl + CW_BAR, MISC + 8, F.wave);
     const float* PRM = (const float*)(F.ws + WS_PRM);
 #define IN(k) (lo <= (k) && (k) < hi)
-#define SEAM(k) do { if (IN(k) && IN((k) + 1)) { if ((k) == 0) grid.sync(); else xcd_barrier(bar); } } while (0)
+#define SEAM(k) do { if (hi - lo > 1) { if ((k) == 0) grid.sync(); else xcd_barrier(bar, F.wave); F.lane = lane_id_asm(); F.tid = F.wave * 64 + F.lane; } } while (0)
     bf16* XN = (bf16*)(F.ws + WS_XN); bf16* ACT = (bf16*)(F.ws + WS_ACT); float* Y = (float*)(F.ws + WS_Y); float* YMo = (float*)(F.ws + WS_YM);
 
-    if (IN(0)) { p0_prologue(F, A); } SEAM(0);
+    if (IN(0)) { for (int rep = 0; rep < REP0; ++rep) p0_prologue(F, A); } SEAM(0);
     if (IN(1)) { pg8::Gemm g{XN, (const bf16*)(F.ws + WS_WGU1), M, NGU, D}; pg8::StaticOrder S; S.init(M, NGU, F.G, (int)blockIdx.x);
-        pg8::EpiSwiGLU E{ACT, FF}; pg8::gemm_phase<pg8::EpiSwiGLU, pg8::StaticOrder, true, true>(F.lds, g, S, E); } SEAM(1);
+        pg8::EpiSwiGLU E{ACT, FF}; pg8::gemm_phase<pg8::EpiSwiGLU, pg8::StaticOrder, true, true>(F.lds, g, S, E, F.wave); } SEAM(1);
     if (IN(2)) { pg8::Gemm g{ACT, (const bf16*)(F.ws + WS_WD1), M, D, FF}; pg8::StaticOrder S; S.init(M, D, F.G, (int)blockIdx.x);
-        pg8::EpiF32 E{Y, D}; pg8::gemm_phase<pg8::EpiF32, pg8::StaticOrder, true, true>(F.lds, g, S, E); } SEAM(2);
-    if (IN(3)) { norm_rows<1>(F, A.in[0], Y, PRM + 6144, 0.5f, F.out, PRM + 7168, XN); } SEAM(3);
+        pg8::PanelRms s1{(float*)(F.ws + WS_X), F.ctl + CW_SEAM, NORM_EPS}, s2{(float*)(F.ws + WS_X) + 65536, F.ctl + CW_SEAM + SEAM_BANK, NORM_EPS};
+        pg8::EpiRmsResRms E{A.in[0], F.out, XN, D, PRM + 6144, 0.5f, PRM + 7168, s1, s2};
+        pg8::gemm_phase<pg8::EpiRmsResRms, pg8::StaticOrder, false, true>(F.lds, g, S, E, F.wave); } SEAM(2);
     if (IN(4)) { pg8::Gemm g{XN, (const bf16*)(F.ws + WS_WIN), M, NPW, D}; pg8::StaticOrder S; S.init(M, NPW, F.G, (int)blockIdx.x);
-        pg8::EpiP E{(bf16*)(F.ws + WS_PRW), PRW, (bf16*)(F.ws + WS_PDF), PDF}; pg8::gemm_phase<pg8::EpiP, pg8::StaticOrder, true, true>(F.lds, g, S, E); } SEAM(4);
-    if (IN(5)) { for (int it = F.vcu; it < NITEM; it += F.G) rwkv_chunk_prep(F, it); } SEAM(5);
-    if (IN(6)) {
+        pg8::EpiP E{(bf16*)(F.ws + WS_PRW), PRW, (bf16*)(F.ws + WS_PDF), PDF}; pg8::gemm_phase<pg8::EpiP, pg8::StaticOrder, true, true>(F.lds, g, S, E, F.wave); } SEAM(4);
+    if (IN(5)) { for (int rep = 0; rep < REP5; ++rep) for (int it = F.vcu; it < NITEM; it += F.G) rwkv_chunk_prep(F, it); } SEAM(5);
+    if (IN(6)) for (int rep = 0; rep < REP6; ++rep) {
         if (F.vcu < BATCH * RW_H) rwkv_state_scan(F, F.vcu);
         LAS unsigned* misc = (LAS unsigned*)(F.lds + L_MISC);
         const attn_body::bf16* Pd = (const attn_body::bf16*)(F.ws + WS_PDF);
         for (;;) {
-            if (F.tid == 0) misc[0] = atomicAdd(F.ctl + CW_QUEUE, 1u);
+            if (F.wave == 0 && lane_id_asm() == 0) misc[0] = atomicAdd(F.ctl + CW_QUEUE + 64 * rep, 1u);
             __syncthreads(); const unsigned idx = misc[0]; __syncthreads();
             if (idx >= 1024u) break;
             const int qb = 15 - (int)(idx >> 6), bhv = (int)(idx & 63u);
-            attn_body::attn_unit<8>(bhv >> 4, bhv & 15, qb, Pd, Pd, Pd, (attn_body::bf16*)(F.ws + WS_O), (char*)lds);
+            attn_body::attn_unit<8>(bhv >> 4, bhv & 15, qb, Pd, Pd, Pd, (attn_body::bf16*)(F.ws + WS_O), (char*)lds, F.wave);
         }
     } SEAM(6);
-    if (IN(7)) { for (int it = F.vcu; it < NITEM; it += F.G) rwkv_chunk_out(F, it); diff_post_rows(F); } SEAM(7);
+    if (IN(7)) { for (int rep = 0; rep < REP7; ++rep) { for (int it = F.vcu; it < NITEM; it += F.G) rwkv_chunk_out(F, it); diff_post_rows(F); } } SEAM(7);
     if (IN(8)) { pg8::Gemm g{(const bf16*)(F.ws + WS_YMIX), (const bf16*)(F.ws + WS_WO), M, D, D}; pg8::StaticOrder S; S.init(M, D, F.G, (int)blockIdx.x);
-        pg8::EpiF32 E{YMo, D}; pg8::gemm_phase<pg8::EpiF32, pg8::StaticOrder, true, true>(F.lds, g, S, E); } SEAM(8);
-    if (IN(9)) { norm_rows<1>(F, F.out, YMo, PRM + 8192, 1.0f, F.out, PRM + 9216, XN); } SEAM(9);
+        pg8::PanelRms s1{(float*)(F.ws + WS_X) + 2 * 65536, F.ctl + CW_SEAM + 2 * SEAM_BANK, NORM_EPS}, s2{(float*)(F.ws + WS_X) + 3 * 65536, F.ctl + CW_SEAM + 3 * SEAM_BANK, NORM_EPS};
+        pg8::EpiRmsResRms E{F.out, F.out, XN, D, PRM + 8192, 1.0f, PRM + 9216, s1, s2};
+        pg8::gemm_phase<pg8::EpiRmsResRms, pg8::StaticOrder, false, true>(F.lds, g, S, E, F.wave); } SEAM(8);
     if (IN(10)) { pg8::Gemm g{XN, (const bf16*)(F.ws + WS_WGU2), M, NGU, D}; pg8::StaticOrder S; S.init(M, NGU, F.G, (int)blockIdx.x);
-        pg8::EpiSwiGLU E{ACT, FF}; pg8::gemm_phase<pg8::EpiSwiGLU, pg8::StaticOrder, true, true>(F.lds, g, S, E); } SEAM(10);
+        pg8::EpiSwiGLU E{ACT, FF}; pg8::gemm_phase<pg8::EpiSwiGLU, pg8::StaticOrder, true, true>(F.lds, g, S, E, F.wave); } SEAM(10);
     if (IN(11)) { pg8::Gemm g{ACT, (const bf16*)(F.ws + WS_WD2), M, D, FF}; pg8::StaticOrder S; S.init(M, D, F.G, (int)blockIdx.x);
-        pg8::EpiF32 E{Y, D}; pg8::gemm_phase<pg8::EpiF32, pg8::StaticOrder, true, true>(F.lds, g, S, E); } SEAM(11);
-    if (IN(12)) { norm_rows<2>(F, F.out, Y, PRM + 10240, 0.5f, F.out, nullptr, nullptr); }
+        pg8::PanelRms s1{(float*)(F.ws + WS_X) + 4 * 65536, F.ctl + CW_SEAM + 4 * SEAM_BANK, NORM_EPS};
+        pg8::EpiRmsRes E{F.out, F.out, D, PRM + 10240, 0.5f, s1};
+        pg8::gemm_phase<pg8::EpiRmsRes, pg8::StaticOrder, false, true>(F.lds, g, S, E, F.wave); }
 #undef IN
 #undef SEAM
 }
```

Result: faster. 1.303 ms (-11.2%).
